# Performance work log

Measured on AMD Instinct MI355X. Metric: run time of the kernel, lower is better.

The kernel has to match this reference:

```python
"""Hybrid bidirectional encoder trunk (DEPTH layers) applied to two request batches with shared weights.

Inputs : x_prompt (BATCH, SEQ, D_MODEL), x_sample (DEC_BATCH, DEC_SEQ, D_MODEL), per-layer weights stacked on a
         leading DEPTH axis.
Outputs: (y_prompt (BATCH, SEQ, D_MODEL), y_sample (DEC_BATCH, DEC_SEQ, D_MODEL)).

Each layer:  x += 1/2 * SwiGLU(RMSNorm(x))
             h  = RMSNorm(x); one combined projection of h feeds four parallel token mixers
                  A dilated sliding-window attention (3 dilation groups, ALiBi, denominator-weighted merge)
                  B multi-head latent attention (low-rank KV, decoupled rotary key), dense bidirectional
                  C windowed grouped-query attention with per-head sink logit and ALiBi, banded blocks
                  D centred depthwise conv + bidirectional RG-LRU, GeLU gate
             each branch -> D_MODEL, merged by per-channel sigmoid gates from h, output projection, residual add
             x += 1/2 * SwiGLU(RMSNorm(x))
Final RMSNorm.
"""
import jax, jax.numpy as jnp
from jax import lax
import numpy as np

D_MODEL = 2048
BATCH = 8
SEQ = 2048
DEPTH = 2
DEC_BATCH = 8
DEC_SEQ = 4096

HEAD_DIM = 64
N_BRANCH = 4
DIL_CONFIGS = ((128, 1), (512, 4), (2048, 16))
N_DIL = 3
A_HEADS = 8
B_HEADS = 8
Q_LORA = 384
KV_LORA = 128
QK_NOPE = 64
QK_ROPE = 32
V_DIM = 64
ROPE_THETA = 10000.0
Q_BLOCK = 128
C_HEADS = 8
C_KV_HEADS = 2
C_RADIUS = 128
LRU_WIDTH = 512
LRU_BLOCKS = 8
LRU_BLOCK = 64
CONV_W = 4
CONV_PAD_L = 2
LRU_C = 8.0
D_FF = 5632
EPS = 1e-6
NEG = -1e30

A_COLS = 3 * N_DIL * A_HEADS * HEAD_DIM
B_COLS = Q_LORA + KV_LORA + QK_ROPE
C_COLS = (C_HEADS + 2 * C_KV_HEADS) * HEAD_DIM
D_COLS = 2 * LRU_WIDTH
G_COLS = N_BRANCH * D_MODEL
N_IN = A_COLS + B_COLS + C_COLS + D_COLS + G_COLS
SPLITS = (A_COLS, A_COLS + B_COLS, A_COLS + B_COLS + C_COLS, A_COLS + B_COLS + C_COLS + D_COLS)


def rms_norm(x, g):
    xf = x.astype(jnp.float32)
    y = xf * lax.rsqrt(jnp.mean(xf * xf, axis=-1, keepdims=True) + EPS)
    return (y * g.astype(jnp.float32)).astype(x.dtype)


def swiglu(x, w1, w3, w2):
    return (jax.nn.silu(x @ w1) * (x @ w3)) @ w2


def alibi_slopes(n):
    return jnp.asarray(2.0 ** (-8.0 * np.arange(1, n + 1) / n), dtype=jnp.float32)


def banded_attention(q, k, v, radius, step, slopes, sink=None):
    '''Bidirectional local attention over |t - s| <= radius (index units).
    q: (N, L, H, dh); k, v: (N, L, G, dh), query head h = g * (H // G) + r uses kv head g.
    Query blocks of size `radius` attend to the three neighbouring key blocks.
    ALiBi bias -slope_h * step * |t - s|; optional per-head sink logit joins the denominator.
    Returns outputs (N, L, H, dh) and log-sum-exp (N, L, H).'''
    n, length, h, dh = q.shape
    g = k.shape[2]
    rep = h // g
    blk = radius
    nb = -(-length // blk)
    pad = nb * blk - length
    qb = jnp.pad(q, ((0, 0), (0, pad), (0, 0), (0, 0))).reshape(n, nb, blk, g, rep, dh)
    kv_pad = ((0, 0), (blk, blk + pad), (0, 0), (0, 0))
    kb = jnp.pad(k, kv_pad).reshape(n, nb + 2, blk, g, dh)
    vb = jnp.pad(v, kv_pad).reshape(n, nb + 2, blk, g, dh)
    kw = jnp.concatenate([kb[:, :-2], kb[:, 1:-1], kb[:, 2:]], axis=2)
    vw = jnp.concatenate([vb[:, :-2], vb[:, 1:-1], vb[:, 2:]], axis=2)
    s = jnp.einsum('nbqgrd,nbkgd->nbgrqk', qb, kw).astype(jnp.float32) * (dh ** -0.5)
    rel = jnp.arange(3 * blk)[None, :] - blk - jnp.arange(blk)[:, None]
    kpos = jnp.arange(nb)[:, None] * blk + jnp.arange(3 * blk)[None, :] - blk
    mask = (jnp.abs(rel) <= radius)[None] & ((kpos >= 0) & (kpos < length))[:, None, :]
    bias = -slopes.reshape(g, rep)[:, :, None, None] * (step * jnp.abs(rel)).astype(jnp.float32)
    s = jnp.where(mask[None, :, None, None], s + bias[None, None], NEG)
    m = jnp.max(s, axis=-1)
    if sink is not None:
        sk = sink.astype(jnp.float32).reshape(g, rep)[None, None, :, :, None]
        m = jnp.maximum(m, sk)
    p = jnp.exp(s - m[..., None])
    l = jnp.sum(p, axis=-1)
    if sink is not None:
        l = l + jnp.exp(sk - m)
    o = jnp.einsum('nbgrqk,nbkgd->nbqgrd', p.astype(v.dtype), vw).astype(jnp.float32)
    o = (o / jnp.moveaxis(l, -1, 2)[..., None]).astype(v.dtype)
    lse = jnp.moveaxis(m + jnp.log(l), -1, 2)
    o = o.reshape(n, nb * blk, h, dh)[:, :length]
    lse = lse.reshape(n, nb * blk, h)[:, :length]
    return o, lse


def to_residue_classes(t, dil):
    b, s = t.shape[:2]
    return t.reshape(b, s // dil, dil, *t.shape[2:]).swapaxes(1, 2).reshape(b * dil, s // dil, *t.shape[2:])


def from_residue_classes(t, b, dil):
    sub = t.shape[1]
    return t.reshape(b, dil, sub, *t.shape[2:]).swapaxes(1, 2).reshape(b, sub * dil, *t.shape[2:])


def dilated_attention(pa):
    b, s = pa.shape[:2]
    qkv = pa.reshape(b, s, 3, N_DIL, A_HEADS, HEAD_DIM)
    slopes = alibi_slopes(A_HEADS)
    outs, lses = [], []
    for gi, (window, dil) in enumerate(DIL_CONFIGS):
        q = to_residue_classes(qkv[:, :, 0, gi], dil)
        k = to_residue_classes(qkv[:, :, 1, gi], dil)
        v = to_residue_classes(qkv[:, :, 2, gi], dil)
        o, lse = banded_attention(q, k, v, window // (2 * dil), dil, slopes)
        outs.append(from_residue_classes(o, b, dil).astype(jnp.float32))
        lses.append(from_residue_classes(lse, b, dil))
    alpha = jax.nn.softmax(jnp.stack(lses, axis=0), axis=0)
    out = jnp.sum(alpha[..., None] * jnp.stack(outs, axis=0), axis=0)
    return out.reshape(b, s, A_HEADS * HEAD_DIM).astype(pa.dtype)


def rope_tables(s):
    inv = ROPE_THETA ** (-jnp.arange(0, QK_ROPE, 2, dtype=jnp.float32) / QK_ROPE)
    ang = jnp.arange(s, dtype=jnp.float32)[:, None] * inv[None, :]
    return jnp.cos(ang), jnp.sin(ang)


def apply_rope(x, cos, sin):
    x1, x2 = jnp.split(x.astype(jnp.float32), 2, axis=-1)
    c, sn = cos[None, :, None, :], sin[None, :, None, :]
    return jnp.concatenate([x1 * c - x2 * sn, x1 * sn + x2 * c], axis=-1).astype(x.dtype)


def mla(pb, q_norm, w_uq, kv_norm, w_ukv):
    b, s = pb.shape[:2]
    cq = pb[..., :Q_LORA]
    ckv = pb[..., Q_LORA:Q_LORA + KV_LORA]
    kr = pb[..., Q_LORA + KV_LORA:]
    q = (rms_norm(cq, q_norm) @ w_uq).reshape(b, s, B_HEADS, QK_NOPE + QK_ROPE)
    kv = (rms_norm(ckv, kv_norm) @ w_ukv).reshape(b, s, B_HEADS, QK_NOPE + V_DIM)
    cos, sin = rope_tables(s)
    q_nope = q[..., :QK_NOPE]
    q_rope = apply_rope(q[..., QK_NOPE:], cos, sin)
    k_nope, v = kv[..., :QK_NOPE], kv[..., QK_NOPE:]
    k_rope = apply_rope(kr[:, :, None, :], cos, sin)[:, :, 0]
    scale = (QK_NOPE + QK_ROPE) ** -0.5
    nb = s // Q_BLOCK
    qn = q_nope.reshape(b, nb, Q_BLOCK, B_HEADS, QK_NOPE).swapaxes(0, 1)
    qr = q_rope.reshape(b, nb, Q_BLOCK, B_HEADS, QK_ROPE).swapaxes(0, 1)

    def query_block(args):
        qn_b, qr_b = args
        sc = (jnp.einsum('bqhd,bkhd->bhqk', qn_b, k_nope)
              + jnp.einsum('bqhr,bkr->bhqk', qr_b, k_rope)).astype(jnp.float32) * scale
        p = jax.nn.softmax(sc, axis=-1)
        return jnp.einsum('bhqk,bkhd->bqhd', p.astype(v.dtype), v)

    o = lax.map(query_block, (qn, qr))
    return o.swapaxes(0, 1).reshape(b, s, B_HEADS * V_DIM)


def windowed_gqa_sink(pc, sink):
    b, s = pc.shape[:2]
    q = pc[..., :C_HEADS * HEAD_DIM].reshape(b, s, C_HEADS, HEAD_DIM)
    k = pc[..., C_HEADS * HEAD_DIM:(C_HEADS + C_KV_HEADS) * HEAD_DIM].reshape(b, s, C_KV_HEADS, HEAD_DIM)
    v = pc[..., (C_HEADS + C_KV_HEADS) * HEAD_DIM:].reshape(b, s, C_KV_HEADS, HEAD_DIM)
    o, _ = banded_attention(q, k, v, C_RADIUS, 1, alibi_slopes(C_HEADS), sink)
    return o.reshape(b, s, C_HEADS * HEAD_DIM)


def lru_combine(c1, c2):
    a1, u1 = c1
    a2, u2 = c2
    return a1 * a2, a2 * u1 + u2


def rg_lru_scan(xc, w_a, b_a, w_x, b_x, lam, reverse):
    b, s, w = xc.shape
    xb = xc.reshape(b, s, LRU_BLOCKS, LRU_BLOCK)
    r = jax.nn.sigmoid(jnp.einsum('bsne,nef->bsnf', xb, w_a).reshape(b, s, w) + b_a)
    i = jax.nn.sigmoid(jnp.einsum('bsne,nef->bsnf', xb, w_x).reshape(b, s, w) + b_x)
    log_a = -LRU_C * r.astype(jnp.float32) * jax.nn.softplus(-lam.astype(jnp.float32))
    a = jnp.exp(log_a)
    u = jnp.sqrt(-jnp.expm1(2.0 * log_a)) * (i * xc).astype(jnp.float32)
    _, hs = lax.associative_scan(lru_combine, (a, u), reverse=reverse, axis=1)
    return hs


def recurrent_branch(pd, conv_w, conv_b, w_a, b_a, w_x, b_x, lam):
    s = pd.shape[1]
    xr, gate = pd[..., :LRU_WIDTH], pd[..., LRU_WIDTH:]
    xp = jnp.pad(xr, ((0, 0), (CONV_PAD_L, CONV_W - 1 - CONV_PAD_L), (0, 0)))
    xc = conv_b
    for tap in range(CONV_W):
        xc = xc + xp[:, tap:tap + s] * conv_w[tap]
    h = (rg_lru_scan(xc, w_a[0], b_a[0], w_x[0], b_x[0], lam[0], False)
         + rg_lru_scan(xc, w_a[1], b_a[1], w_x[1], b_x[1], lam[1], True))
    return h.astype(pd.dtype) * jax.nn.gelu(gate, approximate=True)


def trunk(x, ffn1_norm, ffn1_w1, ffn1_w3, ffn1_w2, mix_norm, w_in, mla_q_norm, mla_w_uq, mla_kv_norm,
          mla_w_ukv, lru_conv_w, lru_conv_b, lru_w_a, lru_b_a, lru_w_x, lru_b_x, lru_lambda, sink_logits,
          w_branch, w_out, ffn2_norm, ffn2_w1, ffn2_w3, ffn2_w2, final_norm):
    for l in range(DEPTH):
        x = x + 0.5 * swiglu(rms_norm(x, ffn1_norm[l]), ffn1_w1[l], ffn1_w3[l], ffn1_w2[l])
        h = rms_norm(x, mix_norm[l])
        pa, pb, pc, pd, pg = jnp.split(h @ w_in[l], SPLITS, axis=-1)
        branches = (
            dilated_attention(pa),
            mla(pb, mla_q_norm[l], mla_w_uq[l], mla_kv_norm[l], mla_w_ukv[l]),
            windowed_gqa_sink(pc, sink_logits[l]),
            recurrent_branch(pd, lru_conv_w[l], lru_conv_b[l], lru_w_a[l], lru_b_a[l], lru_w_x[l],
                             lru_b_x[l], lru_lambda[l]),
        )
        merged = None
        for nbr, y in enumerate(branches):
            gate = jax.nn.sigmoid(pg[..., nbr * D_MODEL:(nbr + 1) * D_MODEL])
            term = gate * (y @ w_branch[l, nbr])
            merged = term if nbr == 0 else merged + term
        x = x + merged @ w_out[l]
        x = x + 0.5 * swiglu(rms_norm(x, ffn2_norm[l]), ffn2_w1[l], ffn2_w3[l], ffn2_w2[l])
    return rms_norm(x, final_norm)


def setup_inputs(seed: int = 0) -> dict:
    key = jax.random.key(seed)
    ks = jax.random.split(key, 32)
    f32 = jnp.float32

    def nrm(k, shape, scale):
        return jax.random.normal(k, shape, f32) * scale

    def gain(k, shape):
        return 1.0 + 0.02 * jax.random.normal(k, shape, f32)

    L = DEPTH
    u = jax.random.uniform(ks[18], (L, 2, LRU_WIDTH), f32, 0.9, 0.999)
    return {
        'x_prompt': nrm(ks[0], (BATCH, SEQ, D_MODEL), 1.0),
        'x_sample': nrm(ks[1], (DEC_BATCH, DEC_SEQ, D_MODEL), 1.0),
        'ffn1_norm': gain(ks[2], (L, D_MODEL)),
        'ffn1_w1': nrm(ks[3], (L, D_MODEL, D_FF), D_MODEL ** -0.5),
        'ffn1_w3': nrm(ks[4], (L, D_MODEL, D_FF), D_MODEL ** -0.5),
        'ffn1_w2': nrm(ks[5], (L, D_FF, D_MODEL), D_FF ** -0.5),
        'mix_norm': gain(ks[6], (L, D_MODEL)),
        'w_in': nrm(ks[7], (L, D_MODEL, N_IN), D_MODEL ** -0.5),
        'mla_q_norm': gain(ks[8], (L, Q_LORA)),
        'mla_w_uq': nrm(ks[9], (L, Q_LORA, B_HEADS * (QK_NOPE + QK_ROPE)), Q_LORA ** -0.5),
        'mla_kv_norm': gain(ks[10], (L, KV_LORA)),
        'mla_w_ukv': nrm(ks[11], (L, KV_LORA, B_HEADS * (QK_NOPE + V_DIM)), KV_LORA ** -0.5),
        'lru_conv_w': nrm(ks[12], (L, CONV_W, LRU_WIDTH), CONV_W ** -0.5),
        'lru_conv_b': nrm(ks[13], (L, LRU_WIDTH), 0.05),
        'lru_w_a': nrm(ks[14], (L, 2, LRU_BLOCKS, LRU_BLOCK, LRU_BLOCK), LRU_BLOCK ** -0.5),
        'lru_b_a': nrm(ks[15], (L, 2, LRU_WIDTH), 0.1),
        'lru_w_x': nrm(ks[16], (L, 2, LRU_BLOCKS, LRU_BLOCK, LRU_BLOCK), LRU_BLOCK ** -0.5),
        'lru_b_x': nrm(ks[17], (L, 2, LRU_WIDTH), 0.1),
        'lru_lambda': jnp.log(u) - jnp.log1p(-u),
        'sink_logits': nrm(ks[19], (L, C_HEADS), 0.5),
        'w_branch': nrm(ks[20], (L, N_BRANCH, 512, D_MODEL), 512 ** -0.5),
        'w_out': nrm(ks[21], (L, D_MODEL, D_MODEL), D_MODEL ** -0.5),
        'ffn2_norm': gain(ks[22], (L, D_MODEL)),
        'ffn2_w1': nrm(ks[23], (L, D_MODEL, D_FF), D_MODEL ** -0.5),
        'ffn2_w3': nrm(ks[24], (L, D_MODEL, D_FF), D_MODEL ** -0.5),
        'ffn2_w2': nrm(ks[25], (L, D_FF, D_MODEL), D_FF ** -0.5),
        'final_norm': gain(ks[26], (D_MODEL,)),
    }


def reference(x_prompt, x_sample, ffn1_norm, ffn1_w1, ffn1_w3, ffn1_w2, mix_norm, w_in, mla_q_norm,
              mla_w_uq, mla_kv_norm, mla_w_ukv, lru_conv_w, lru_conv_b, lru_w_a, lru_b_a, lru_w_x, lru_b_x,
              lru_lambda, sink_logits, w_branch, w_out, ffn2_norm, ffn2_w1, ffn2_w3, ffn2_w2, final_norm):
    weights = (ffn1_norm, ffn1_w1, ffn1_w3, ffn1_w2, mix_norm, w_in, mla_q_norm, mla_w_uq, mla_kv_norm,
               mla_w_ukv, lru_conv_w, lru_conv_b, lru_w_a, lru_b_a, lru_w_x, lru_b_x, lru_lambda, sink_logits,
               w_branch, w_out, ffn2_norm, ffn2_w1, ffn2_w3, ffn2_w2, final_norm)
    y_prompt = trunk(x_prompt, *weights)
    y_sample = trunk(x_sample, *weights)
    return (y_prompt, y_sample)
```

## Files before the change

### kernel.hip

```cpp
#include <hip/hip_runtime.h>
#include <cstdio>
#include <cstdint>

#define DI __device__ __forceinline__
#define LAS __attribute__((address_space(3)))
#define GAS __attribute__((address_space(1)))

typedef unsigned short bf16_t;
typedef short bf16x8 __attribute__((ext_vector_type(8)));
typedef short s16x4 __attribute__((ext_vector_type(4)));
typedef float f32x4 __attribute__((ext_vector_type(4)));
typedef float f32x2 __attribute__((ext_vector_type(2)));
typedef float f32x16 __attribute__((ext_vector_type(16)));
typedef unsigned u32x4 __attribute__((ext_vector_type(4)));
typedef unsigned u32x2 __attribute__((ext_vector_type(2)));

typedef GAS float gf32; typedef GAS bf16_t gbf16; typedef GAS unsigned char gu8; typedef GAS f32x4 gf32x4; typedef GAS f32x2 gf32x2; typedef GAS u32x4 gu32x4; typedef GAS u32x2 gu32x2; typedef GAS bf16x8 gbf16x8;

constexpr int DM = 2048, DFF = 5632, DEPTH = 2;
constexpr int M_PROMPT = 8 * 2048, M_SAMPLE = 8 * 4096, MTOT = M_PROMPT + M_SAMPLE;
constexpr int MC = 8192;
constexpr int NCHUNK = MTOT / MC;
constexpr int N_IN = 15136;
constexpr int NPROJ = 7168, NGATE = 8192, NIN_PAD = NPROJ + NGATE;
constexpr int PC_AQ = 0, PC_AK = 1536, PC_AV = 3072, PC_CQ = 4608, PC_CKV = 4992, PC_KR = 5120, PC_C = 5376, PC_XR = 6144, PC_GT = 6656;
constexpr float EPS = 1e-6f;
constexpr float LOG2E = 1.4426950408889634f, LN2 = 0.6931471805599453f;

constexpr size_t MiB = 1u << 20;
constexpr size_t WS_CTL = 0, CTL_ZERO_BYTES = 1 * MiB;
constexpr size_t WS_ROPE = 1 * MiB;
constexpr size_t WS_SS = 2 * MiB;
constexpr size_t WS_WUP = 8 * MiB;
constexpr size_t WS_WDN = WS_WUP + 88 * MiB;
constexpr size_t WS_WIN = WS_WDN + 44 * MiB;
constexpr size_t WS_WBR = WS_WIN + 60 * MiB;
constexpr size_t WS_WOUT = WS_WBR + 8 * MiB;
constexpr size_t WS_WUQ = WS_WOUT + 8 * MiB;
constexpr size_t WS_WUKV = WS_WUQ + 1 * MiB;
constexpr size_t WS_WLRU = WS_WUKV + 1 * MiB;
constexpr size_t WS_XB = 220 * MiB;
constexpr size_t WS_BIG = 412 * MiB;
constexpr size_t WS_PROJ = WS_BIG;
constexpr size_t WS_G = WS_PROJ + 112 * MiB;
constexpr size_t WS_Y = WS_G + 128 * MiB;
constexpr size_t WS_MG = WS_Y + 32 * MiB;
constexpr size_t WS_QB = WS_MG + 32 * MiB;
constexpr size_t WS_KVB = WS_QB + 12 * MiB;
constexpr size_t WS_XC = WS_KVB + 16 * MiB;
constexpr size_t WS_AU = WS_XC + 8 * MiB;
constexpr size_t WS_OA = WS_AU + 64 * MiB;
constexpr size_t WS_LSE = WS_OA + 24 * MiB;
constexpr size_t WS_QSS = WS_LSE + 1 * MiB;
constexpr size_t WS_KSS = WS_QSS + 512 * 1024;
constexpr size_t WS_SUMF = WS_KSS + 512 * 1024;
constexpr size_t WS_SUMB = WS_SUMF + 1 * MiB;
constexpr size_t WS_CINF = WS_SUMB + 1 * MiB;
constexpr size_t WS_CINB = WS_CINF + 512 * 1024;
constexpr size_t WS_MIX_END = WS_CINB + 512 * 1024;
constexpr size_t WS_END = WS_BIG + 528 * MiB;
static_assert(WS_WLRU + 1 * MiB <= WS_XB && WS_XB + 192 * MiB <= WS_BIG && WS_MIX_END <= WS_END, "d_ws map");

constexpr int CW_BAR = 4096;

constexpr int RING_BYTES = 131072;
constexpr int LDSCTL_OFF = RING_BYTES, MISC_OFF = LDSCTL_OFF + 320;
constexpr int LDS_BYTES = 147456;
constexpr int NWAVES = 8, NTHREADS = 512;

typedef __attribute__((address_space(4))) const unsigned long long kargp_t;
DI unsigned long long ldk(int i) { kargp_t* ka = (kargp_t*)__builtin_amdgcn_kernarg_segment_ptr(); asm volatile("" : "+s"(ka)); return ka[i]; }
DI const gf32* kin(int i) { return (const gf32*)ldk(i); }
DI gf32* kout() { return (gf32*)ldk(27); }
DI gu8* kws() { return (gu8*)ldk(28); }
DI int ltid() { int t = threadIdx.x; asm volatile("" : "+v"(t)); return t; }
DI int lgrid() { int g = gridDim.x; asm volatile("" : "+s"(g)); return g; }
DI int lbid() { int b = blockIdx.x; asm volatile("" : "+s"(b)); return b; }
DI float bf2f(unsigned short b) { return __uint_as_float((unsigned)b << 16); }
DI unsigned f2bf(float f) { unsigned u = __float_as_uint(f); return (u + 0x7fffu + ((u >> 16) & 1u)) >> 16; }
DI unsigned pk2(float lo, float hi) { return f2bf(lo) | (f2bf(hi) << 16); }
DI void unpack8(const u32x4 w, float (&f)[8]) {
    f[0] = __uint_as_float(w.x << 16); f[1] = __uint_as_float(w.x & 0xffff0000u); f[2] = __uint_as_float(w.y << 16); f[3] = __uint_as_float(w.y & 0xffff0000u);
    f[4] = __uint_as_float(w.z << 16); f[5] = __uint_as_float(w.z & 0xffff0000u); f[6] = __uint_as_float(w.w << 16); f[7] = __uint_as_float(w.w & 0xffff0000u);
}
DI u32x4 pack8(const float (&o)[8]) { u32x4 w; w.x = pk2(o[0], o[1]); w.y = pk2(o[2], o[3]); w.z = pk2(o[4], o[5]); w.w = pk2(o[6], o[7]); return w; }
DI float sigmoidf_(float x) { return 1.f / (1.f + __expf(-x)); }
DI float wave_sum(float v) {
#pragma unroll
    for (int o = 1; o < 64; o <<= 1) v += __shfl_xor(v, o);
    return v;
}

namespace pg8 {
constexpr int BM = 256, BK = 64, HALF = 128, HTB = HALF * BK * 2, STAGE_BYTES = 8 * HTB, NXCD = 8, WGM = 8;
__host__ __device__ __forceinline__ int lds_byte(int r, int c) { const int st = (r >> 4) * 2 + (c >> 5), rr = r & 15, cc = c & 31, ob = rr * 64 + cc * 2; return st * 1024 + (ob ^ (((ob >> 9) & 1) << 5)); }
__host__ __device__ __forceinline__ void stage_rc(int b, int& R, int& C) { const int st = b / 1024, sb = b % 1024, swz = sb ^ (((sb >> 9) & 1) << 5); R = (st >> 1) * 16 + swz / 64; C = (st & 1) * 32 + (swz % 64) / 2; }
__host__ __device__ __forceinline__ int perm32(int rho) { const int n = rho >> 4, i = rho & 15; return 8 * (i >> 2) + 4 * n + (i & 3); }

DI void glds16s(unsigned voff, const void* sbase, unsigned lds_dst) { unsigned keep;
    asm volatile("s_mov_b32 %0, m0\n\ts_mov_b32 m0, %3\n\ts_nop 0\n\tglobal_load_lds_dwordx4 %1, %2\n\ts_mov_b32 m0, %0" : "=&s"(keep) : "v"(voff), "s"(sbase), "s"(lds_dst) : "memory"); }
struct Unit { int pm, pn; };
struct Gemm { const gbf16* A; const gbf16* Bt; int M, N, K, lda, ldb, apn_shift, apn_stride; };

struct StaticOrder {
    int nM, nN, nwg, G, c;
    DI void init(int M, int N, int G_, int c_) { nM = M / BM; nN = N / BM; nwg = nM * nN; G = G_; c = c_; }
    DI bool next(int i, Unit& u) const {
        const long L = (long)i * G + c; if (L >= nwg) return false;
        int wgid = (int)L; { const int q = nwg / NXCD, r = nwg % NXCD, xcd = wgid % NXCD, off = wgid / NXCD; wgid = (xcd < r ? xcd * (q + 1) : r * (q + 1) + (xcd - r) * q) + off; }
        const int nig = WGM * nN, gid = wgid / nig, fm = gid * WGM, gsz = (nM - fm) < WGM ? (nM - fm) : WGM;
        u.pm = fm + ((wgid % nig) % gsz); u.pn = (wgid % nig) / gsz; return true;
    }
};

template <class Epi, bool ALIGN_EPI>
DI void gemm_phase(LAS unsigned char* lds, const Gemm g, const StaticOrder& S, const Epi& E) {
    const int tid = ltid(), wid = __builtin_amdgcn_readfirstlane(tid >> 6), lane = tid & 63, wr = wid >> 2, wc = wid & 3, fr = lane & 15, fq = lane >> 4;
    const int nt = g.K / BK;
    unsigned voffA[2], voffB[2];
#pragma unroll
    for (int i = 0; i < 2; ++i) { int R, C; stage_rc(tid * 16 + i * 8192, R, C); const int Rb = Epi::PERM ? ((R & ~31) + perm32(R & 31)) : R;
        voffA[i] = (unsigned)(R * g.lda + C) * 2u; voffB[i] = (unsigned)(Rb * g.ldb + C) * 2u; }
    const size_t kstep = (size_t)(BK * 2);
    const size_t hstepA = (size_t)HALF * g.lda * 2, hstepB = (size_t)HALF * g.ldb * 2;
    const size_t tstepA = 2 * hstepA, tstepB = 2 * hstepB;
    const unsigned ldsw = (unsigned)wid * 1024u, lds32 = (unsigned)(uintptr_t)lds;
    const int aoff = lds_byte(wr * 64 + fr, fq * 8), boff = lds_byte(wc * 32 + fr, fq * 8);
#define PG8_UA(u) ((const char*)g.A + (size_t)(u).pm * tstepA + (size_t)(((u).pn >> g.apn_shift) * g.apn_stride) * 2)
#define PG8_UB(u) ((const char*)g.Bt + (size_t)(u).pn * tstepB)
#define PG8_SA(b, h) (((b) * 2 + (h)) * HTB)
#define PG8_SB(b, h) ((4 + (b) * 2 + (h)) * HTB)
#define PG8_STAGE(bufoff, gbase, voff) do { _Pragma("unroll") for (int _i = 0; _i < 2; ++_i) \
        glds16s((voff)[_i], (const void*)(gbase), lds32 + (unsigned)(bufoff) + ldsw + (unsigned)_i * 8192u); } while (0)
#define PG8_LDA(dst, b, h) do { _Pragma("unroll") for (int m = 0; m < 4; ++m) _Pragma("unroll") for (int k = 0; k < 2; ++k) dst[m][k] = *(const LAS bf16x8*)(lds + PG8_SA(b, h) + aoff + m * 2048 + k * 1024); } while (0)
#define PG8_LDB(dst, b, h) do { _Pragma("unroll") for (int n = 0; n < 2; ++n) _Pragma("unroll") for (int k = 0; k < 2; ++k) dst[n][k] = *(const LAS bf16x8*)(lds + PG8_SB(b, h) + boff + n * 2048 + k * 1024); } while (0)
#define PG8_MMA(ai, bj, At, Bt) do { __builtin_amdgcn_s_setprio(1); _Pragma("unroll") for (int m = 0; m < 4; ++m) _Pragma("unroll") for (int n = 0; n < 2; ++n) _Pragma("unroll") for (int k = 0; k < 2; ++k) \
        acc[ai][bj][m][n] = __builtin_amdgcn_mfma_f32_16x16x32_bf16(Bt[n][k], At[m][k], acc[ai][bj][m][n], 0, 0, 0); __builtin_amdgcn_s_setprio(0); } while (0)
#define PG8_WAIT_V(n) asm volatile("s_waitcnt vmcnt(" #n ")" ::: "memory")
#define PG8_WAIT_L(n) asm volatile("s_waitcnt lgkmcnt(" #n ")" ::: "memory")
#define PG8_BAR __builtin_amdgcn_s_barrier()
#define PG8_SCHED __builtin_amdgcn_sched_barrier(0)
    Unit cur, nxt; int ui = 0;
    if (!S.next(0, cur)) return;
    f32x4 acc[2][2][4][2];
#pragma unroll
    for (int a = 0; a < 2; ++a)
#pragma unroll
        for (int b = 0; b < 2; ++b)
#pragma unroll
            for (int m = 0; m < 4; ++m)
#pragma unroll
                for (int n = 0; n < 2; ++n) acc[a][b][m][n] = (f32x4){0.f, 0.f, 0.f, 0.f};
    bf16x8 At[4][2], B0[2][2], B1[2][2];
    const char* cA = PG8_UA(cur); const char* cB = PG8_UB(cur);
    PG8_STAGE(PG8_SB(0, 0), cB, voffB); PG8_STAGE(PG8_SB(0, 1), cB + hstepB, voffB); PG8_STAGE(PG8_SA(0, 0), cA, voffA); PG8_STAGE(PG8_SA(0, 1), cA + hstepA, voffA);
    if (wr == 1) PG8_BAR;
    PG8_WAIT_V(2); PG8_BAR;
    PG8_STAGE(PG8_SB(1, 0), cB + kstep, voffB); PG8_STAGE(PG8_SA(1, 0), cA + kstep, voffA); PG8_STAGE(PG8_SB(1, 1), cB + hstepB + kstep, voffB);
    PG8_WAIT_V(6); PG8_BAR;
    for (;;) {
        const bool has_next = S.next(ui + 1, nxt);
        const char* nA = has_next ? PG8_UA(nxt) : cA; const char* nB = has_next ? PG8_UB(nxt) : cB;
        for (int t = 0; t < nt; t += 2) {
            const bool last = (t == nt - 2);
            const char* a1 = cA + (size_t)(t + 1) * kstep;
            const char* a2 = last ? nA : cA + (size_t)(t + 2) * kstep; const char* b2 = last ? nB : cB + (size_t)(t + 2) * kstep;
            const char* a3 = a2 + kstep; const char* b3 = b2 + kstep;
            PG8_LDB(B0, 0, 0); PG8_LDB(B1, 0, 1); PG8_SCHED; PG8_LDA(At, 0, 0); PG8_STAGE(PG8_SA(1, 1), a1 + hstepA, voffA);
            PG8_WAIT_V(8); PG8_WAIT_L(0); PG8_BAR; PG8_MMA(0, 0, At, B0); PG8_MMA(0, 1, At, B1); PG8_BAR; PG8_SCHED;
            PG8_LDA(At, 0, 1); PG8_STAGE(PG8_SB(0, 0), b2, voffB); PG8_STAGE(PG8_SB(0, 1), b2 + hstepB, voffB); PG8_STAGE(PG8_SA(0, 0), a2, voffA);
            PG8_WAIT_V(8); PG8_WAIT_L(0); PG8_BAR; PG8_MMA(1, 0, At, B0); PG8_MMA(1, 1, At, B1); PG8_BAR; PG8_SCHED;
            PG8_LDB(B0, 1, 0); PG8_LDB(B1, 1, 1); PG8_SCHED; PG8_LDA(At, 1, 0); PG8_STAGE(PG8_SA(0, 1), a2 + hstepA, voffA);
            PG8_WAIT_V(8); PG8_WAIT_L(0); PG8_BAR; PG8_MMA(0, 0, At, B0); PG8_MMA(0, 1, At, B1); PG8_BAR; PG8_SCHED;
            PG8_LDA(At, 1, 1); PG8_STAGE(PG8_SB(1, 0), b3, voffB); PG8_STAGE(PG8_SB(1, 1), b3 + hstepB, voffB); PG8_STAGE(PG8_SA(1, 0), a3, voffA);
            PG8_WAIT_V(8); PG8_WAIT_L(0); PG8_BAR; PG8_MMA(1, 0, At, B0); PG8_MMA(1, 1, At, B1); PG8_BAR; PG8_SCHED;
            if constexpr (Epi::MID) { if (!last && ((t + 2) & 7) == 0) E.mid(acc, cur, (t + 2) >> 3, wr, wc, fr, fq); }
        }
        if constexpr (ALIGN_EPI) { if (wr == 0) PG8_BAR; }
        E(acc, cur, wr, wc, fr, fq);
        if (!has_next) break;
#pragma unroll
        for (int a = 0; a < 2; ++a)
#pragma unroll
            for (int b = 0; b < 2; ++b)
#pragma unroll
                for (int m = 0; m < 4; ++m)
#pragma unroll
                    for (int n = 0; n < 2; ++n) acc[a][b][m][n] = (f32x4){0.f, 0.f, 0.f, 0.f};
        cur = nxt; cA = nA; cB = nB; ++ui;
        if constexpr (ALIGN_EPI) { if (wr == 1) PG8_BAR; }
    }
    PG8_WAIT_V(0);
    if constexpr (!ALIGN_EPI) { if (wr == 0) PG8_BAR; }
    PG8_BAR;
#undef PG8_UA
#undef PG8_UB
#undef PG8_SA
#undef PG8_SB
#undef PG8_STAGE
#undef PG8_LDA
#undef PG8_LDB
#undef PG8_MMA
#undef PG8_WAIT_V
#undef PG8_WAIT_L
#undef PG8_BAR
#undef PG8_SCHED
}
}

namespace epi {
using pg8::Unit;
typedef const f32x4 (&AccC)[2][2][4][2];
typedef f32x4 (&AccM)[2][2][4][2];

DI void row_rstd32(const gf32* SS, int rowb, int fq, float invn, float (&rs)[2][4]) {
#pragma unroll
    for (int ai = 0; ai < 2; ++ai)
#pragma unroll
        for (int m = 0; m < 4; ++m) {
            const gf32x4* p = (const gf32x4*)(SS + (size_t)(rowb + ai * 128 + m * 16) * 32) + fq * 2;
            const f32x4 a = p[0], b = p[1];
            float s = ((a.x + a.y) + (a.z + a.w)) + ((b.x + b.y) + (b.z + b.w));
            s += __shfl_xor(s, 16); s += __shfl_xor(s, 32);
            rs[ai][m] = rsqrtf(s * invn + EPS);
        }
}
DI void rope8(float (&o)[8], const gf32* tab, int fq) {
    const f32x4 c0 = *(const gf32x4*)(tab + fq * 8), c1 = *(const gf32x4*)(tab + fq * 8 + 4);
    float a, b;
    a = o[0]; b = o[1]; o[0] = a * c0.x - b * c0.y; o[1] = a * c0.y + b * c0.x;
    a = o[2]; b = o[3]; o[2] = a * c0.z - b * c0.w; o[3] = a * c0.w + b * c0.z;
    a = o[4]; b = o[5]; o[4] = a * c1.x - b * c1.y; o[5] = a * c1.y + b * c1.x;
    a = o[6]; b = o[7]; o[6] = a * c1.z - b * c1.w; o[7] = a * c1.w + b * c1.z;
}

struct EpiSwiGLU {
    static constexpr bool PERM = true, MID = false;
    DI void operator()(AccC acc, const Unit& u, int wr, int wc, int fr, int fq) const {
        gu8* ws = kws(); gbf16* U = (gbf16*)(ws + WS_BIG); const gf32* SS = (const gf32*)(ws + WS_SS);
        const int rowb = u.pm * 256 + wr * 64 + fr; float rs[2][4]; row_rstd32(SS, rowb, fq, 1.f / (float)DM, rs);
        const int col = u.pn * 128 + wc * 32 + 8 * fq;
#pragma unroll
        for (int ai = 0; ai < 2; ++ai)
#pragma unroll
            for (int m = 0; m < 4; ++m) { const float r = rs[ai][m]; float o[8];
#pragma unroll
                for (int n = 0; n < 2; ++n)
#pragma unroll
                    for (int e = 0; e < 4; ++e) { const float a = acc[ai][0][m][n][e] * r, b = acc[ai][1][m][n][e] * r; o[4 * n + e] = a * b / (1.f + __expf(-a)); }
                *(gu32x4*)(U + (size_t)(rowb + ai * 128 + m * 16) * DFF + col) = pack8(o); }
    }
};

struct EpiResidual {
    static constexpr bool PERM = false, MID = false;
    int row0; float s;
    DI void operator()(AccC acc, const Unit& u, int wr, int wc, int fr, int fq) const {
        gu8* ws = kws(); gf32* X = kout(); gbf16* XB = (gbf16*)(ws + WS_XB); gf32* SS = (gf32*)(ws + WS_SS);
        const int rowb = row0 + u.pm * 256 + wr * 64 + fr, colb = u.pn * 256 + wc * 32 + 4 * fq;
#pragma unroll
        for (int ai = 0; ai < 2; ++ai)
#pragma unroll
            for (int m = 0; m < 4; ++m) { const int row = rowb + ai * 128 + m * 16; float ss = 0.f;
                gf32* xr = X + (size_t)row * DM + colb; gbf16* xb = XB + (size_t)row * DM + colb;
#pragma unroll
                for (int bj = 0; bj < 2; ++bj)
#pragma unroll
                    for (int n = 0; n < 2; ++n) { const int off = bj * 128 + n * 16; f32x4 x = *(const gf32x4*)(xr + off); x = x + acc[ai][bj][m][n] * s;
                        *(gf32x4*)(xr + off) = x; ss += (x.x * x.x + x.y * x.y) + (x.z * x.z + x.w * x.w);
                        u32x2 w; w.x = pk2(x.x, x.y); w.y = pk2(x.z, x.w); *(gu32x2*)(xb + off) = w; }
                ss += __shfl_xor(ss, 16); ss += __shfl_xor(ss, 32);
                if (fq == 0) SS[(size_t)row * 32 + u.pn * 4 + wc] = ss;
                asm volatile("" ::: "memory"); }
    }
};

struct EpiProj {
    static constexpr bool PERM = true, MID = false;
    int row0; int Lmask;
    DI void operator()(AccC acc, const Unit& u, int wr, int wc, int fr, int fq) const {
        gu8* ws = kws();
        const int rowb = u.pm * 256 + wr * 64 + fr; float rs[2][4]; row_rstd32((const gf32*)(ws + WS_SS) + (size_t)row0 * 32, rowb, fq, 1.f / (float)DM, rs);
        const int pn = u.pn, colin = wc * 32 + 8 * fq;
        if (pn >= 28) {
            gbf16* G = (gbf16*)(ws + WS_G);
#pragma unroll
            for (int ai = 0; ai < 2; ++ai)
#pragma unroll
                for (int m = 0; m < 4; ++m) { const int row = rowb + ai * 128 + m * 16; const float r = rs[ai][m];
#pragma unroll
                    for (int bj = 0; bj < 2; ++bj) { float o[8];
#pragma unroll
                        for (int n = 0; n < 2; ++n)
#pragma unroll
                            for (int e = 0; e < 4; ++e) o[4 * n + e] = sigmoidf_(acc[ai][bj][m][n][e] * r);
                        *(gu32x4*)(G + (size_t)row * NGATE + (pn - 28) * 256 + bj * 128 + colin) = pack8(o); } }
        } else {
            gbf16* PROJ = (gbf16*)(ws + WS_PROJ); gf32* QSS = (gf32*)(ws + WS_QSS); gf32* KSS = (gf32*)(ws + WS_KSS); const gf32* ROPE = (const gf32*)(ws + WS_ROPE);
            const float sc = (pn < 6 || pn == 21 || pn == 22) ? 0.125f * LOG2E : 1.f;
#pragma unroll
            for (int ai = 0; ai < 2; ++ai)
#pragma unroll
                for (int m = 0; m < 4; ++m) { const int row = rowb + ai * 128 + m * 16; const float r = rs[ai][m] * sc; float sq[2];
#pragma unroll
                    for (int bj = 0; bj < 2; ++bj) { float o[8]; float q = 0.f;
#pragma unroll
                        for (int n = 0; n < 2; ++n)
#pragma unroll
                            for (int e = 0; e < 4; ++e) { const float v = acc[ai][bj][m][n][e] * r; o[4 * n + e] = v; q += v * v; }
                        sq[bj] = q;
                        if (pn == 20 && bj == 0 && wc == 0) rope8(o, ROPE + (size_t)(row & Lmask) * 32, fq);
                        *(gu32x4*)(PROJ + (size_t)row * NPROJ + pn * 256 + bj * 128 + colin) = pack8(o); }
                    if (pn == 18 || pn == 19) {
                        float a = sq[0], b = sq[1];
                        a += __shfl_xor(a, 16); a += __shfl_xor(a, 32); b += __shfl_xor(b, 16); b += __shfl_xor(b, 32);
                        if (fq == 0) { if (pn == 18) QSS[(size_t)row * 8 + wc] = a + b; else { QSS[(size_t)row * 8 + 4 + wc] = a; KSS[(size_t)row * 4 + wc] = b; } }
                    } }
        }
    }
};

struct EpiMlaQ {
    static constexpr bool PERM = true, MID = false;
    int Lmask;
    DI void operator()(AccC acc, const Unit& u, int wr, int wc, int fr, int fq) const {
        gu8* ws = kws(); gbf16* QB = (gbf16*)(ws + WS_QB); const gf32* QSS = (const gf32*)(ws + WS_QSS); const gf32* ROPE = (const gf32*)(ws + WS_ROPE);
        const float scale = 0.10206207261596577f * LOG2E;
        const int rowb = u.pm * 256 + wr * 64 + fr, colin = u.pn * 256 + wc * 32 + 8 * fq;
#pragma unroll
        for (int ai = 0; ai < 2; ++ai)
#pragma unroll
            for (int m = 0; m < 4; ++m) { const int row = rowb + ai * 128 + m * 16;
                const f32x4 a = *(const gf32x4*)(QSS + (size_t)row * 8), b = *(const gf32x4*)(QSS + (size_t)row * 8 + 4);
                const float r = rsqrtf((((a.x + a.y) + (a.z + a.w)) + ((b.x + b.y) + (b.z + b.w))) * (1.f / 384.f) + EPS) * scale;
#pragma unroll
                for (int bj = 0; bj < 2; ++bj) { float o[8];
#pragma unroll
                    for (int n = 0; n < 2; ++n)
#pragma unroll
                        for (int e = 0; e < 4; ++e) o[4 * n + e] = acc[ai][bj][m][n][e] * r;
                    if (u.pn == 2) rope8(o, ROPE + (size_t)(row & Lmask) * 32, fq);
                    *(gu32x4*)(QB + (size_t)row * 768 + colin + bj * 128) = pack8(o); } }
    }
};
struct EpiMlaKV {
    static constexpr bool PERM = true, MID = false;
    DI void operator()(AccC acc, const Unit& u, int wr, int wc, int fr, int fq) const {
        gu8* ws = kws(); gbf16* KVB = (gbf16*)(ws + WS_KVB); const gf32* KSS = (const gf32*)(ws + WS_KSS);
        const int rowb = u.pm * 256 + wr * 64 + fr, colin = u.pn * 256 + wc * 32 + 8 * fq;
#pragma unroll
        for (int ai = 0; ai < 2; ++ai)
#pragma unroll
            for (int m = 0; m < 4; ++m) { const int row = rowb + ai * 128 + m * 16;
                const f32x4 a = *(const gf32x4*)(KSS + (size_t)row * 4);
                const float r = rsqrtf(((a.x + a.y) + (a.z + a.w)) * (1.f / 128.f) + EPS);
#pragma unroll
                for (int bj = 0; bj < 2; ++bj) { float o[8];
#pragma unroll
                    for (int n = 0; n < 2; ++n)
#pragma unroll
                        for (int e = 0; e < 4; ++e) o[4 * n + e] = acc[ai][bj][m][n][e] * r;
                    *(gu32x4*)(KVB + (size_t)row * 1024 + colin + bj * 128) = pack8(o); } }
    }
};
struct EpiLru {
    static constexpr bool PERM = true, MID = false;
    int layer;
    DI void operator()(AccC acc, const Unit& u, int wr, int wc, int fr, int fq) const {
        gu8* ws = kws(); gf32* AU = (gf32*)(ws + WS_AU); const gbf16* XC = (const gbf16*)(ws + WS_XC);
        const gf32* b_a = kin(15) + layer * 1024; const gf32* b_x = kin(17) + layer * 1024; const gf32* lam = kin(18) + layer * 1024;
        const int rowb = u.pm * 256 + wr * 64 + fr, ch0 = u.pn * 64 + wc * 16 + 4 * fq;
#pragma unroll
        for (int bj = 0; bj < 2; ++bj) {
            const f32x4 ba = *(const gf32x4*)(b_a + bj * 512 + ch0), bx = *(const gf32x4*)(b_x + bj * 512 + ch0), lm = *(const gf32x4*)(lam + bj * 512 + ch0);
            float sp[4];
#pragma unroll
            for (int e = 0; e < 4; ++e) sp[e] = -8.f * log1pf(__expf(-lm[e]));
#pragma unroll
            for (int ai = 0; ai < 2; ++ai)
#pragma unroll
                for (int m = 0; m < 4; ++m) { const int row = rowb + ai * 128 + m * 16;
                    const u32x2 xw = *(const gu32x2*)(XC + (size_t)row * 512 + ch0);
                    const float xc[4] = {__uint_as_float(xw.x << 16), __uint_as_float(xw.x & 0xffff0000u), __uint_as_float(xw.y << 16), __uint_as_float(xw.y & 0xffff0000u)};
                    float o[8];
#pragma unroll
                    for (int e = 0; e < 4; ++e) { const float pr = acc[ai][bj][m][e >> 1][(e & 1) * 2], pi = acc[ai][bj][m][e >> 1][(e & 1) * 2 + 1];
                        const float r = sigmoidf_(pr + ba[e]), ig = sigmoidf_(pi + bx[e]);
                        const float la = r * sp[e]; const float a1 = __expf(la); o[2 * e] = a1; o[2 * e + 1] = sqrtf(fmaxf(1.f - a1 * a1, 0.f)) * (ig * xc[e]); }
                    gf32* dst = AU + ((size_t)(row * 2 + bj) * 512 + ch0) * 2;
                    *(gf32x4*)dst = (f32x4){o[0], o[1], o[2], o[3]}; *(gf32x4*)(dst + 4) = (f32x4){o[4], o[5], o[6], o[7]};
                    asm volatile("" ::: "memory"); }
        }
    }
};
struct EpiBranch {
    static constexpr bool PERM = true, MID = true;
    DI void mid(AccM acc, const Unit& u, int b, int wr, int wc, int fr, int fq) const {
        const gbf16* G = (const gbf16*)(kws() + WS_G);
        const int rowb = u.pm * 256 + wr * 64 + fr, col = u.pn * 256 + wc * 32 + 8 * fq;
#pragma unroll
        for (int ai = 0; ai < 2; ++ai)
#pragma unroll
            for (int m = 0; m < 4; ++m) { const gbf16* gp = G + (size_t)(rowb + ai * 128 + m * 16) * NGATE + col;
#pragma unroll
                for (int bj = 0; bj < 2; ++bj) { const u32x4 w0 = *(const gu32x4*)(gp + (b - 1) * 2048 + bj * 128), w1 = *(const gu32x4*)(gp + b * 2048 + bj * 128);
                    float g0[8], g1[8]; unpack8(w0, g0); unpack8(w1, g1);
#pragma unroll
                    for (int n = 0; n < 2; ++n)
#pragma unroll
                        for (int e = 0; e < 4; ++e) acc[ai][bj][m][n][e] *= fmaxf(g0[4 * n + e], 1e-18f) * __builtin_amdgcn_rcpf(fmaxf(g1[4 * n + e], 1e-18f)); } }
    }
    DI void operator()(AccC acc, const Unit& u, int wr, int wc, int fr, int fq) const {
        gu8* ws = kws(); const gbf16* G = (const gbf16*)(ws + WS_G); gbf16* MG = (gbf16*)(ws + WS_MG);
        const int rowb = u.pm * 256 + wr * 64 + fr, col = u.pn * 256 + wc * 32 + 8 * fq;
#pragma unroll
        for (int ai = 0; ai < 2; ++ai)
#pragma unroll
            for (int m = 0; m < 4; ++m) { const int row = rowb + ai * 128 + m * 16;
#pragma unroll
                for (int bj = 0; bj < 2; ++bj) { const u32x4 w3 = *(const gu32x4*)(G + (size_t)row * NGATE + 3 * 2048 + col + bj * 128); float g3[8]; unpack8(w3, g3); float o[8];
#pragma unroll
                    for (int n = 0; n < 2; ++n)
#pragma unroll
                        for (int e = 0; e < 4; ++e) o[4 * n + e] = acc[ai][bj][m][n][e] * fmaxf(g3[4 * n + e], 1e-18f);
                    *(gu32x4*)(MG + (size_t)row * DM + col + bj * 128) = pack8(o); } }
    }
};
}

namespace att {
typedef short v4i16_t __attribute__((ext_vector_type(4)));
constexpr int KSTR64 = 144, KSTR96 = 208, VSTR = 192;
DI int crow(int r, int h) { return (r & 3) + 8 * (r >> 2) + 4 * h; }
DI s16x4 vtr(const LAS unsigned char* p) { return __builtin_bit_cast(s16x4, __builtin_amdgcn_ds_read_tr16_b64_v4i16((LAS v4i16_t*)p)); }
DI unsigned cvtpk(float lo, float hi) { typedef __bf16 bf2 __attribute__((ext_vector_type(2))); f32x2 v = {lo, hi}; bf2 b = __builtin_convertvector(v, bf2); return __builtin_bit_cast(unsigned, b); }

struct NoMask { DI float operator()(float s, int) const { return s; } };
struct BandMask {
    int kq; float slope2; int R;
    DI float operator()(float s, int koff) const { const int rel = kq + koff; const int ar = rel < 0 ? -rel : rel; return ar <= R ? s - slope2 * (float)ar : -1e30f; }
};

template <int NKS, int KSTR, class Mask>
DI void tile(const LAS unsigned char* kt, const LAS unsigned char* vt, const bf16x8 (&qf)[NKS], f32x16 (&o)[2], float& m, float& l, int lane, const Mask& mk) {
    const int r32 = lane & 31, h = lane >> 5;
    f32x16 s;
#pragma unroll
    for (int r = 0; r < 16; ++r) s[r] = 0.f;
    const LAS unsigned char* kp = kt + r32 * KSTR + h * 16;
#pragma unroll
    for (int ks = 0; ks < NKS; ++ks) { const bf16x8 kf = *(const LAS bf16x8*)(kp + ks * 32); s = __builtin_amdgcn_mfma_f32_32x32x16_bf16(kf, qf[ks], s, 0, 0, 0); }
    float tmax = -1e30f;
#pragma unroll
    for (int r = 0; r < 16; ++r) { s[r] = mk(s[r], crow(r, h)); tmax = fmaxf(tmax, s[r]); }
    tmax = fmaxf(tmax, __shfl_xor(tmax, 32));
    const float mnew = fmaxf(m, tmax);
    if (__any(mnew > m)) { const float al = __builtin_amdgcn_exp2f(m - mnew); l *= al;
#pragma unroll
        for (int r = 0; r < 16; ++r) { o[0][r] *= al; o[1][r] *= al; } }
    m = mnew;
    float p[16]; float ps = 0.f;
#pragma unroll
    for (int r = 0; r < 16; ++r) { p[r] = s[r] > -1e29f ? __builtin_amdgcn_exp2f(s[r] - mnew) : 0.f; ps += p[r]; }
    l += ps;
    bf16x8 pf[2];
#pragma unroll
    for (int st = 0; st < 2; ++st) { u32x4 w; w.x = cvtpk(p[8 * st], p[8 * st + 1]); w.y = cvtpk(p[8 * st + 2], p[8 * st + 3]); w.z = cvtpk(p[8 * st + 4], p[8 * st + 5]); w.w = cvtpk(p[8 * st + 6], p[8 * st + 7]);
        pf[st] = __builtin_bit_cast(bf16x8, w); }
    const int i16 = lane & 15, q4 = i16 >> 2, p4 = i16 & 3, g1 = (lane >> 4) & 1;
    const LAS unsigned char* vp = vt + (4 * h + q4) * VSTR + g1 * 32 + p4 * 8;
#pragma unroll
    for (int db = 0; db < 2; ++db)
#pragma unroll
        for (int st = 0; st < 2; ++st) {
            const s16x4 lo = vtr(vp + (16 * st) * VSTR + db * 64), hi = vtr(vp + (16 * st + 8) * VSTR + db * 64);
            const bf16x8 vf = (bf16x8){lo[0], lo[1], lo[2], lo[3], hi[0], hi[1], hi[2], hi[3]};
            o[db] = __builtin_amdgcn_mfma_f32_32x32x16_bf16(vf, pf[st], o[db], 0, 0, 0);
        }
}
DI void store_o(const f32x16 (&o)[2], float inv, gbf16* Orow, int h) {
#pragma unroll
    for (int db = 0; db < 2; ++db)
#pragma unroll
        for (int g4 = 0; g4 < 4; ++g4) { u32x2 w; w.x = pk2(o[db][4 * g4] * inv, o[db][4 * g4 + 1] * inv); w.y = pk2(o[db][4 * g4 + 2] * inv, o[db][4 * g4 + 3] * inv);
            *(gu32x2*)(Orow + 32 * db + 8 * g4 + 4 * h) = w; }
}

template <int R, bool SINK>
DI void banded_unit(LAS unsigned char* lds, const gbf16* Kp, const gbf16* Vp, size_t rs, int w0, int w1, bool active, const gbf16* Qp, int qw, float slope2, float sink2,
                    gbf16* Op, size_t ors, gf32* Lp, size_t lrs) {
    constexpr int VOFF = 384 * KSTR64;
    const int tid = ltid(), lane = tid & 63, r32 = lane & 31, h = lane >> 5;
    const int nrow = w1 - w0;
    for (int idx = tid; idx < nrow * 8; idx += NTHREADS) { const int i = idx >> 3, c = idx & 7;
        const u32x4 kv = *(const gu32x4*)(Kp + (size_t)(w0 + i) * rs + c * 8); const u32x4 vv = *(const gu32x4*)(Vp + (size_t)(w0 + i) * rs + c * 8);
        *(LAS u32x4*)(lds + i * KSTR64 + c * 16) = kv; *(LAS u32x4*)(lds + VOFF + i * VSTR + c * 16) = vv; }
    __syncthreads();
    if (active) {
        bf16x8 qf[4];
        const gbf16* qrow = Qp + (size_t)(qw + r32) * rs;
#pragma unroll
        for (int ks = 0; ks < 4; ++ks) qf[ks] = *(const gbf16x8*)(qrow + 16 * ks + 8 * h);
        f32x16 o[2];
#pragma unroll
        for (int r = 0; r < 16; ++r) { o[0][r] = 0.f; o[1][r] = 0.f; }
        float m = -1e30f, l = 0.f;
        int k0 = qw - R; if (k0 < w0) k0 = w0; int k1 = qw + 32 + R; if (k1 > w1) k1 = w1;
        for (int kt = k0; kt < k1; kt += 32) {
            BandMask mk; mk.kq = kt - (qw + r32); mk.slope2 = slope2; mk.R = R;
            tile<4, KSTR64, BandMask>(lds + (kt - w0) * KSTR64, lds + VOFF + (kt - w0) * VSTR, qf, o, m, l, lane, mk);
        }
        l += __shfl_xor(l, 32);
        if (SINK) l += __builtin_amdgcn_exp2f(sink2 - m);
        const float inv = 1.f / l;
        store_o(o, inv, Op + (size_t)(qw + r32) * ors, h);
        if (Lp != nullptr && h == 0) Lp[(size_t)(qw + r32) * lrs] = (m + __builtin_amdgcn_logf(l)) * LN2;
    }
    __syncthreads();
}

DI void mla_unit(LAS unsigned char* lds, const gbf16* Kn, const gbf16* Kr, const gbf16* Vp, int L, const gbf16* Qn, const gbf16* Qr, gbf16* Op) {
    constexpr int BUF = 128 * KSTR96 + 128 * VSTR, VOFF = 128 * KSTR96;
    const int tid = ltid(), lane = tid & 63, r32 = lane & 31, h = lane >> 5, wid = tid >> 6;
    bf16x8 qf[6];
    { const gbf16* qn = Qn + (size_t)(wid * 32 + r32) * 768; const gbf16* qr = Qr + (size_t)(wid * 32 + r32) * 768;
#pragma unroll
      for (int ks = 0; ks < 4; ++ks) qf[ks] = *(const gbf16x8*)(qn + 16 * ks + 8 * h);
#pragma unroll
      for (int ks = 0; ks < 2; ++ks) qf[4 + ks] = *(const gbf16x8*)(qr + 16 * ks + 8 * h); }
    f32x16 o[2];
#pragma unroll
    for (int r = 0; r < 16; ++r) { o[0][r] = 0.f; o[1][r] = 0.f; }
    float m = -1e30f, l = 0.f;
    u32x4 pre[5];
    const int ns = L / 128;
#define MLA_LOAD(st) do { _Pragma("unroll") for (int j = 0; j < 5; ++j) { const int idx = tid + NTHREADS * j, row = idx / 20, c = idx % 20; const size_t key = (size_t)(st) * 128 + row; \
        const gbf16* src = c < 8 ? Kn + key * 1024 + c * 8 : (c < 12 ? Kr + key * NPROJ + (c - 8) * 8 : Vp + key * 1024 + (c - 12) * 8); pre[j] = *(const gu32x4*)src; } } while (0)
#define MLA_WRITE(b) do { _Pragma("unroll") for (int j = 0; j < 5; ++j) { const int idx = tid + NTHREADS * j, row = idx / 20, c = idx % 20; \
        LAS unsigned char* dst = lds + (b) * BUF + (c < 12 ? row * KSTR96 + c * 16 : VOFF + row * VSTR + (c - 12) * 16); *(LAS u32x4*)dst = pre[j]; } } while (0)
    MLA_LOAD(0); MLA_WRITE(0);
    __syncthreads();
    for (int st = 0; st < ns; ++st) {
        const int b = st & 1;
        if (st + 1 < ns) MLA_LOAD(st + 1);
#pragma unroll 1
        for (int j = 0; j < 4; ++j) tile<6, KSTR96, NoMask>(lds + b * BUF + j * 32 * KSTR96, lds + b * BUF + VOFF + j * 32 * VSTR, qf, o, m, l, lane, NoMask());
        if (st + 1 < ns) MLA_WRITE(b ^ 1);
        __syncthreads();
    }
#undef MLA_LOAD
#undef MLA_WRITE
    l += __shfl_xor(l, 32);
    store_o(o, 1.f / l, Op + (size_t)(wid * 32 + r32) * DM, h);
}
}

#define XB_TMO      128
#define XB_XCNT(j)  (256  + 64 * (j))
#define XB_XSUB(j)  (1280 + 64 * (j))
#define XB_XGEN(j)  (2304 + 64 * (j))
#define XB_TOP      3328
#define XB_TOPGEN   3392
#define XCD_BAR_WORDS 3456
#define XB_SPIN_CAP (1u << 20)

DI unsigned xb_ld(unsigned* p)              { return __hip_atomic_load(p, __ATOMIC_RELAXED, __HIP_MEMORY_SCOPE_AGENT); }
DI unsigned xb_add(unsigned* p, unsigned v) { return __hip_atomic_fetch_add(p, v, __ATOMIC_RELAXED, __HIP_MEMORY_SCOPE_AGENT); }
DI unsigned xb_xcc_id() { return (unsigned)__builtin_amdgcn_s_getreg((3 << 11) | 20) & 0xFu; }
#define XB_SPIN(cond, bar) do { unsigned _sp = 0; while (cond) { __builtin_amdgcn_s_sleep(1); \
    if ((++_sp & 255u) == 0u) { if (xb_ld(&(bar)[XB_TMO])) break; if (_sp > XB_SPIN_CAP) { atomicAdd(&(bar)[XB_TMO], 1u); break; } } } } while (0)

struct XcdBarrier { unsigned* bar; unsigned x; volatile LAS unsigned* st; };

DI XcdBarrier xcd_barrier_post(unsigned* bar, volatile LAS unsigned* st) {
    XcdBarrier b; b.bar = bar; b.x = xb_xcc_id(); b.st = st;
    if (threadIdx.x == 0) (void)xb_add(&bar[XB_XCNT(b.x)], 1u);
    return b;
}
DI void xcd_barrier_complete(unsigned* bar, unsigned x, unsigned& nloc, unsigned& nx) {
    const unsigned G = gridDim.x * gridDim.y * gridDim.z;
    unsigned sum, cnt, mine, sp = 0u;
    for (;;) {
        sum = 0u; cnt = 0u; mine = 0u;
#pragma unroll
        for (unsigned j = 0; j < 16; ++j) { const unsigned c = xb_ld(&bar[XB_XCNT(j)]); sum += c; cnt += (c > 0u) ? 1u : 0u; mine = (j == x) ? c : mine; }
        if (sum == G) break;
        __builtin_amdgcn_s_sleep(1);
        if ((++sp & 255u) == 0u) { if (xb_ld(&bar[XB_TMO])) break; if (sp > XB_SPIN_CAP) { atomicAdd(&bar[XB_TMO], 1u); break; } }
    }
    nloc = mine > 0u ? mine : 1u; nx = cnt > 0u ? cnt : 1u;
}
DI void xcd_barrier(const XcdBarrier& b) {
    asm volatile("s_waitcnt vmcnt(0)" ::: "memory");
    __syncthreads();
    if (threadIdx.x == 0) {
        unsigned* bar = b.bar;
        __builtin_amdgcn_s_waitcnt(0);
        unsigned nloc = b.st[0], nx = b.st[1];
        if (nloc == 0u) { xcd_barrier_complete(bar, b.x, nloc, nx); b.st[0] = nloc; b.st[1] = nx; }
        const unsigned old = xb_add(&bar[XB_XSUB(b.x)], 1u);
        const unsigned gen = old / nloc;
        if (old + 1u == (gen + 1u) * nloc) {
            __builtin_amdgcn_fence(__ATOMIC_RELEASE, "agent");
            asm volatile("s_waitcnt vmcnt(0)" ::: "memory");
            const unsigned og = xb_add(&bar[XB_TOP], 1u);
            const unsigned tg = og / nx;
            if (og + 1u == (tg + 1u) * nx) xb_add(&bar[XB_TOPGEN], 1u);
            else XB_SPIN(xb_ld(&bar[XB_TOPGEN]) == tg, bar);
            __builtin_amdgcn_fence(__ATOMIC_ACQUIRE, "agent");
            xb_add(&bar[XB_XGEN(b.x)], 1u);
            asm volatile("s_waitcnt vmcnt(0)" ::: "memory");
        } else {
            XB_SPIN(xb_ld(&bar[XB_XGEN(b.x)]) == gen, bar);
            __builtin_amdgcn_fence(__ATOMIC_ACQUIRE, "agent");
            asm volatile("s_waitcnt vmcnt(0)" ::: "memory");
        }
    }
    __syncthreads();
}

template <class Src>
DI void conv_item(const Src src, gbf16* WT, int K, int nblk, int item, LAS float* scr, int lane) {
    const int kb = item / nblk, nb = item % nblk, k0 = 64 * kb, n0 = 32 * nb;
#pragma unroll 8
    for (int i = 0; i < 32; ++i) { const int kk = 2 * i + (lane >> 5); scr[kk * 33 + (lane & 31)] = src(k0 + kk, n0 + (lane & 31)); }
    asm volatile("s_waitcnt lgkmcnt(0)" ::: "memory");
    const int c = lane & 7;
#pragma unroll
    for (int j = 0; j < 4; ++j) { const int n = (lane >> 3) + 8 * j; const LAS float* s = scr + (8 * c) * 33 + n;
        u32x4 o; o.x = pk2(s[0 * 33], s[1 * 33]); o.y = pk2(s[2 * 33], s[3 * 33]); o.z = pk2(s[4 * 33], s[5 * 33]); o.w = pk2(s[6 * 33], s[7 * 33]);
        *(gu32x4*)(WT + (size_t)(n0 + n) * K + k0 + 8 * c) = o; }
    asm volatile("s_waitcnt lgkmcnt(0)" ::: "memory");
}
struct SrcUp { const gf32* w1; const gf32* w3; const gf32* g;
    DI float operator()(int k, int n) const { const int j = (n >> 8) * 128 + (n & 127); const uintptr_t d = (uintptr_t)w3 - (uintptr_t)w1;
        const gf32* w = (const gf32*)((uintptr_t)w1 + ((n & 128) ? d : (uintptr_t)0)); return w[(size_t)k * DFF + j] * g[k]; } };
struct SrcPlain { const gf32* w; int N;
    DI float operator()(int k, int n) const { return w[(size_t)k * N + n]; } };
struct SrcIn { const gf32* w; const gf32* g;
    DI float operator()(int k, int n) const {
        int s;
        if (n < 5120) s = n;
        else if (n < 5152) { const int j = n - 5120; s = 5120 + (j >> 1) + 16 * (j & 1); }
        else if (n < 5376) s = -1;
        else if (n < 6144) s = 5152 + (n - 5376);
        else if (n < 7168) s = 5920 + (n - 6144);
        else s = 6944 + (n - 7168);
        return s < 0 ? 0.f : w[(size_t)k * N_IN + s] * g[k]; } };
struct SrcUq { const gf32* w; const gf32* g;
    DI float operator()(int k, int n) const { int s; if (n < 512) s = (n >> 6) * 96 + (n & 63); else { const int j = n - 512, hh = j >> 5, jj = j & 31; s = hh * 96 + 64 + (jj >> 1) + 16 * (jj & 1); }
        return w[(size_t)k * 768 + s] * g[k]; } };
struct SrcUkv { const gf32* w; const gf32* g;
    DI float operator()(int k, int n) const { if (k >= 128) return 0.f; const int s = (n < 512) ? (n >> 6) * 128 + (n & 63) : ((n - 512) >> 6) * 128 + 64 + (n & 63);
        return w[(size_t)k * 1024 + s] * g[k]; } };
struct SrcLru { const gf32* wa; const gf32* wx;
    DI float operator()(int k, int n) const { const int b = n >> 8, dir = (n >> 7) & 1, e = (n & 127) >> 1, jq = k >> 6, ei = k & 63; if (jq != (b & 3)) return 0.f;
        const uintptr_t d = (uintptr_t)wx - (uintptr_t)wa; const gf32* w = (const gf32*)((uintptr_t)wa + ((n & 1) ? d : (uintptr_t)0)); return w[((size_t)(dir * 8 + b) * 64 + ei) * 64 + e]; } };
struct SrcBr { const gf32* w;
    DI float operator()(int k, int n) const { return w[(size_t)k * DM + n]; } };

#ifndef PH_P0
#define PH_P0 1
#endif
#ifndef PH_WCONV
#define PH_WCONV 1
#endif
#ifndef PH_M1
#define PH_M1 1
#endif
#ifndef PH_M2A
#define PH_M2A 1
#endif
#ifndef PH_M2B
#define PH_M2B 1
#endif
#ifndef PH_M2C
#define PH_M2C 1
#endif
#ifndef PH_M3
#define PH_M3 1
#endif
#ifndef PH_MX
#define PH_MX 1
#endif
#ifndef PH_S1
#define PH_S1 1
#endif
#ifndef PH_MY
#define PH_MY 1
#endif
#ifndef PH_S2
#define PH_S2 1
#endif
#ifndef PH_MZ
#define PH_MZ 1
#endif
#ifndef PH_S3
#define PH_S3 1
#endif
#ifndef PH_MERGE
#define PH_MERGE 1
#endif
#ifndef PH_M7
#define PH_M7 1
#endif
#ifndef PH_M8
#define PH_M8 1
#endif
#ifndef PH_UP
#define PH_UP 1
#endif
#ifndef PH_DN
#define PH_DN 1
#endif
#ifndef PH_FIN
#define PH_FIN 1
#endif
struct Params { const float* in[27]; float* out; unsigned char* ws; };

#define GRID_BAR() do { XcdBarrier bar_; bar_.bar = (unsigned*)(kws() + WS_CTL) + CW_BAR; bar_.x = xb_xcc_id(); bar_.st = (volatile LAS unsigned*)(lds + MISC_OFF) + 8; xcd_barrier(bar_); } while (0)

__global__ void __launch_bounds__(NTHREADS, 2) trunk_fwd(Params P) {
    extern __shared__ __attribute__((aligned(16))) unsigned char lds_raw[];
    LAS unsigned char* lds = (LAS unsigned char*)lds_raw;
    (void)P;
    {
        const int tid = ltid();
        for (int u = tid; u < (LDS_BYTES - LDSCTL_OFF) / 4; u += NTHREADS) ((LAS unsigned*)(lds + LDSCTL_OFF))[u] = 0u;
        __syncthreads();
        (void)xcd_barrier_post((unsigned*)(kws() + WS_CTL) + CW_BAR, (volatile LAS unsigned*)(lds + MISC_OFF) + 8);
    }

#if PH_P0
    {
        const int tid = ltid(), lane = tid & 63, wave = tid >> 6, G = lgrid(), bid = lbid();
        gu8* ws = kws(); gf32* X = kout(); gbf16* XB = (gbf16*)(ws + WS_XB); gf32* SS = (gf32*)(ws + WS_SS); gf32* ROPE = (gf32*)(ws + WS_ROPE);
        const gf32* xp = kin(0); const gf32* xs = kin(1);
        for (int i = bid * NTHREADS + tid; i < 4096 * 16; i += G * NTHREADS) { const int pos = i >> 4, j = i & 15;
            const float inv = __builtin_amdgcn_exp2f(-(float)j * (13.287712379549449f / 16.f));
            const float ang = (float)pos * inv;
            double rev = (double)ang * 0.15915494309189535; rev -= (double)(long long)rev;
            ROPE[2 * i] = __builtin_amdgcn_cosf((float)rev); ROPE[2 * i + 1] = __builtin_amdgcn_sinf((float)rev); }
        for (int r = bid * NWAVES + wave; r < MTOT; r += G * NWAVES) {
            const gf32* src = (r < M_PROMPT) ? xp + (size_t)r * DM : xs + (size_t)(r - M_PROMPT) * DM;
            const gf32x4* xr = (const gf32x4*)src + lane; f32x4 v[8]; float s = 0.f;
#pragma unroll
            for (int j = 0; j < 8; ++j) { v[j] = xr[64 * j]; s += (v[j].x * v[j].x + v[j].y * v[j].y) + (v[j].z * v[j].z + v[j].w * v[j].w); }
            s = wave_sum(s);
            gf32x4* xo = (gf32x4*)(X + (size_t)r * DM) + lane; gu32x2* bo = (gu32x2*)(XB + (size_t)r * DM) + lane;
#pragma unroll
            for (int j = 0; j < 8; ++j) { xo[64 * j] = v[j]; u32x2 w; w.x = pk2(v[j].x, v[j].y); w.y = pk2(v[j].z, v[j].w); bo[64 * j] = w; }
            if (lane < 32) SS[(size_t)r * 32 + lane] = (lane == 0) ? s : 0.f;
        }
    }
#endif

#pragma unroll 1
    for (int layer = 0; layer < DEPTH; ++layer) {
#if PH_WCONV
        {
            const int tid = ltid(), lane = tid & 63, wave = tid >> 6, G = lgrid(), bid = lbid();
            LAS float* scr = (LAS float*)(lds + wave * 16384);
            gu8* ws = kws();
            const size_t wsz = (size_t)DM * DFF;
            constexpr int I_UP = (DM / 64) * (11264 / 32), I_DN = (DFF / 64) * (DM / 32), I_IN = (DM / 64) * (NIN_PAD / 32), I_SQ = (DM / 64) * (DM / 32);
            constexpr int I_UQ = (384 / 64) * (768 / 32), I_UKV = (256 / 64) * (1024 / 32), I_LRU = (256 / 64) * (2048 / 32);
            constexpr int NITEMS = 2 * I_UP + 2 * I_DN + I_IN + 2 * I_SQ + I_UQ + I_UKV + I_LRU;
#pragma unroll 1
            for (int it = bid * NWAVES + wave; it < NITEMS; it += G * NWAVES) {
                int r = it;
                if (r < I_UP) { const SrcUp s{kin(3) + layer * wsz, kin(4) + layer * wsz, kin(2) + layer * DM}; conv_item(s, (gbf16*)(ws + WS_WUP), DM, 11264 / 32, r, scr, lane); continue; } r -= I_UP;
                if (r < I_UP) { const SrcUp s{kin(23) + layer * wsz, kin(24) + layer * wsz, kin(22) + layer * DM}; conv_item(s, (gbf16*)(ws + WS_WUP) + (size_t)11264 * DM, DM, 11264 / 32, r, scr, lane); continue; } r -= I_UP;
                if (r < I_DN) { const SrcPlain s{kin(5) + layer * wsz, DM}; conv_item(s, (gbf16*)(ws + WS_WDN), DFF, DM / 32, r, scr, lane); continue; } r -= I_DN;
                if (r < I_DN) { const SrcPlain s{kin(25) + layer * wsz, DM}; conv_item(s, (gbf16*)(ws + WS_WDN) + (size_t)DM * DFF, DFF, DM / 32, r, scr, lane); continue; } r -= I_DN;
                if (r < I_IN) { const SrcIn s{kin(7) + (size_t)layer * DM * N_IN, kin(6) + layer * DM}; conv_item(s, (gbf16*)(ws + WS_WIN), DM, NIN_PAD / 32, r, scr, lane); continue; } r -= I_IN;
                if (r < I_SQ) { const SrcBr s{kin(20) + (size_t)layer * 4 * 512 * DM}; conv_item(s, (gbf16*)(ws + WS_WBR), DM, DM / 32, r, scr, lane); continue; } r -= I_SQ;
                if (r < I_SQ) { const SrcPlain s{kin(21) + (size_t)layer * DM * DM, DM}; conv_item(s, (gbf16*)(ws + WS_WOUT), DM, DM / 32, r, scr, lane); continue; } r -= I_SQ;
                if (r < I_UQ) { const SrcUq s{kin(9) + (size_t)layer * 384 * 768, kin(8) + layer * 384}; conv_item(s, (gbf16*)(ws + WS_WUQ), 384, 768 / 32, r, scr, lane); continue; } r -= I_UQ;
                if (r < I_UKV) { const SrcUkv s{kin(11) + (size_t)layer * 128 * 1024, kin(10) + layer * 128}; conv_item(s, (gbf16*)(ws + WS_WUKV), 256, 1024 / 32, r, scr, lane); continue; } r -= I_UKV;
                { const SrcLru s{kin(14) + (size_t)layer * 2 * 8 * 64 * 64, kin(16) + (size_t)layer * 2 * 8 * 64 * 64}; conv_item(s, (gbf16*)(ws + WS_WLRU), 256, 2048 / 32, r, scr, lane); }
            }
        }
#endif
        GRID_BAR();

#pragma unroll 1
        for (int f = 0; f < 2; ++f) {
            if (f == 1) {
#pragma unroll 1
                for (int ch = 0; ch < NCHUNK; ++ch) {
                    const int row0 = ch * MC; const int L = (row0 < M_PROMPT) ? 2048 : 4096; const int nseq = MC / L;
#if PH_M1
                    {
                        gu8* ws = kws();
                        pg8::Gemm g{(const gbf16*)(ws + WS_XB) + (size_t)row0 * DM, (const gbf16*)(ws + WS_WIN), MC, NIN_PAD, DM, DM, DM, 0, 0}; pg8::StaticOrder S; S.init(MC, NIN_PAD, lgrid(), lbid());
                        epi::EpiProj E{row0, L - 1};
                        pg8::gemm_phase<epi::EpiProj, true>(lds, g, S, E);
                    }
#endif
                    GRID_BAR();
                    {
#if PH_M2A
                        {
                            const int tid = ltid(), G = lgrid(), bid = lbid();
                            gu8* ws = kws(); const gbf16* PROJ = (const gbf16*)(ws + WS_PROJ); gbf16* XC = (gbf16*)(ws + WS_XC);
                            const gf32* cw = kin(12) + layer * 4 * 512; const gf32* cb = kin(13) + layer * 512;
                            for (int idx = bid * NTHREADS + tid; idx < MC * 64; idx += G * NTHREADS) { const int row = idx >> 6, c8 = (idx & 63) * 8, pos = row & (L - 1);
                                float a[8];
                                { const f32x4 b0 = *(const gf32x4*)(cb + c8), b1 = *(const gf32x4*)(cb + c8 + 4); a[0] = b0.x; a[1] = b0.y; a[2] = b0.z; a[3] = b0.w; a[4] = b1.x; a[5] = b1.y; a[6] = b1.z; a[7] = b1.w; }
#pragma unroll
                                for (int tap = 0; tap < 4; ++tap) { const int p2 = pos + tap - 2; if (p2 >= 0 && p2 < L) {
                                    const u32x4 xw = *(const gu32x4*)(PROJ + (size_t)(row + tap - 2) * NPROJ + PC_XR + c8); float xv[8]; unpack8(xw, xv);
                                    const f32x4 w0 = *(const gf32x4*)(cw + tap * 512 + c8), w1 = *(const gf32x4*)(cw + tap * 512 + c8 + 4);
                                    a[0] += xv[0] * w0.x; a[1] += xv[1] * w0.y; a[2] += xv[2] * w0.z; a[3] += xv[3] * w0.w; a[4] += xv[4] * w1.x; a[5] += xv[5] * w1.y; a[6] += xv[6] * w1.z; a[7] += xv[7] * w1.w; } }
                                *(gu32x4*)(XC + (size_t)row * 512 + c8) = pack8(a); }
                        }
#endif
#if PH_M2B
                        {
                            gu8* ws = kws();
                            pg8::Gemm g{(const gbf16*)(ws + WS_PROJ) + PC_CQ, (const gbf16*)(ws + WS_WUQ), MC, 768, 384, NPROJ, 384, 0, 0}; pg8::StaticOrder S; S.init(MC, 768, lgrid(), lbid());
                            epi::EpiMlaQ E{L - 1};
                            pg8::gemm_phase<epi::EpiMlaQ, true>(lds, g, S, E);
                        }
#endif
#if PH_M2C
                        {
                            gu8* ws = kws();
                            pg8::Gemm g{(const gbf16*)(ws + WS_PROJ) + PC_CKV, (const gbf16*)(ws + WS_WUKV), MC, 1024, 256, NPROJ, 256, 0, 0}; pg8::StaticOrder S; S.init(MC, 1024, lgrid(), (lbid() + 160) % lgrid());
                            epi::EpiMlaKV E{};
                            pg8::gemm_phase<epi::EpiMlaKV, true>(lds, g, S, E);
                        }
#endif
                    }
                    GRID_BAR();
#if PH_M3
                    {
                        gu8* ws = kws();
                        pg8::Gemm g{(const gbf16*)(ws + WS_XC), (const gbf16*)(ws + WS_WLRU), MC, 2048, 256, 512, 256, 2, 256}; pg8::StaticOrder S; S.init(MC, 2048, lgrid(), lbid());
                        epi::EpiLru E{layer};
                        pg8::gemm_phase<epi::EpiLru, true>(lds, g, S, E);
                    }
#endif
                    GRID_BAR();
#if PH_MX
                    {
                        const int G = lgrid(), bid = lbid();
                        gu8* ws = kws(); const gbf16* PROJ = (const gbf16*)(ws + WS_PROJ); const gbf16* KVB = (const gbf16*)(ws + WS_KVB); const gbf16* QB = (const gbf16*)(ws + WS_QB); gbf16* Y = (gbf16*)(ws + WS_Y);
                        const int nqb = L / 256, nunits = nseq * 8 * nqb;
#pragma unroll 1
                        for (int ui = bid; ui < nunits; ui += G) { const int qb = ui % nqb, hd = (ui / nqb) & 7, sq = ui / (nqb * 8);
                            const size_t srow = (size_t)sq * L, qrow = srow + (size_t)qb * 256;
                            att::mla_unit(lds, KVB + srow * 1024 + hd * 64, PROJ + srow * NPROJ + PC_KR, KVB + srow * 1024 + 512 + hd * 64, L,
                                          QB + qrow * 768 + hd * 64, QB + qrow * 768 + 512 + hd * 32, Y + qrow * DM + 512 + hd * 64);
                            __syncthreads(); }
                    }
#endif
#if PH_S1
                    {
                        const int tid = ltid(), G = lgrid(), bid = lbid();
                        gu8* ws = kws(); const gf32x2* AU2 = (const gf32x2*)(ws + WS_AU); gf32x2* SUMF = (gf32x2*)(ws + WS_SUMF); gf32x2* SUMB = (gf32x2*)(ws + WS_SUMB);
                        for (int idx = bid * NTHREADS + tid; idx < (MC / 32) * 512; idx += G * NTHREADS) { const int c = idx & 511, blk = idx >> 9;
                            const gf32x2* au = AU2 + (size_t)blk * 32 * 1024 + c;
                            float Pf = 1.f, Hf = 0.f, Pb = 1.f, Hb = 0.f;
#pragma unroll 8
                            for (int t = 0; t < 32; ++t) { const f32x2 v = au[(size_t)t * 1024]; Hf = v.x * Hf + v.y; Pf *= v.x; }
#pragma unroll 8
                            for (int t = 31; t >= 0; --t) { const f32x2 v = au[(size_t)t * 1024 + 512]; Hb = v.x * Hb + v.y; Pb *= v.x; }
                            SUMF[idx] = (f32x2){Pf, Hf}; SUMB[idx] = (f32x2){Pb, Hb}; }
                    }
#endif
                    GRID_BAR();
#if PH_MY
                    {
                        const int tid = ltid(), wave = __builtin_amdgcn_readfirstlane(tid >> 6), G = lgrid(), bid = lbid();
                        gu8* ws = kws(); const gbf16* PROJ = (const gbf16*)(ws + WS_PROJ); gbf16* OA = (gbf16*)(ws + WS_OA); gf32* LSE = (gf32*)(ws + WS_LSE);
                        int ubase = 0;
#pragma unroll 1
                        for (int gi = 0; gi < 3; ++gi) {
                            const int dil = (gi == 0) ? 1 : (gi == 1 ? 4 : 16); const int Lv = L / dil; const int QBR = Lv < 256 ? Lv : 256; const int nqb = Lv / QBR, nvs = nseq * dil;
                            const int nun = 8 * nvs * nqb;
                            int first = (bid - ubase) % G; if (first < 0) first += G;
#pragma unroll 1
                            for (int ui = first; ui < nun; ui += G) { const int qb = ui % nqb, vs = (ui / nqb) % nvs, hd = ui / (nqb * nvs); const int sq = vs / dil, res = vs % dil;
                                const size_t base = (size_t)sq * L + res;
                                const int q0 = qb * QBR; int w0 = q0 - 64; if (w0 < 0) w0 = 0; int w1 = q0 + QBR + 64; if (w1 > Lv) w1 = Lv;
                                const int qw = q0 + wave * 32; const bool active = wave * 32 < QBR;
                                att::banded_unit<64, false>(lds, PROJ + base * NPROJ + PC_AK + gi * 512 + hd * 64, PROJ + base * NPROJ + PC_AV + gi * 512 + hd * 64, (size_t)dil * NPROJ, w0, w1, active,
                                                            PROJ + base * NPROJ + PC_AQ + gi * 512 + hd * 64, qw, exp2f(-(float)(hd + 1)) * (float)dil * LOG2E, 0.f,
                                                            OA + ((size_t)gi * MC + base) * 512 + hd * 64, (size_t)dil * 512, LSE + ((size_t)gi * MC + base) * 8 + hd, (size_t)dil * 8); }
                            ubase += nun;
                        }
                    }
#endif
#if PH_S2
                    {
                        const int tid = ltid(), lane = tid & 63, wave = tid >> 6, G = lgrid(), bid = lbid();
                        gu8* ws = kws();
                        const int NC = L / 32, cpl = NC / 64, nitems = nseq * 2 * 512;
                        for (int it = bid * NWAVES + wave; it < nitems; it += G * NWAVES) { const int c = it & 511, dir = (it >> 9) & 1, sq = it >> 10;
                            const gf32x2* sum = (const gf32x2*)(ws + (dir ? WS_SUMB : WS_SUMF)) + (size_t)sq * NC * 512 + c; gf32* cin = (gf32*)(ws + (dir ? WS_CINB : WS_CINF)) + (size_t)sq * NC * 512 + c;
                            const int kA = cpl * lane, tA = dir ? NC - 1 - kA : kA, tB = dir ? tA - 1 : tA + 1;
                            const f32x2 e0 = sum[(size_t)tA * 512]; f32x2 e1 = (f32x2){1.f, 0.f}; if (cpl == 2) e1 = sum[(size_t)tB * 512];
                            float Ep = e1.x * e0.x, Eh = e1.x * e0.y + e1.y;
#pragma unroll
                            for (int off = 1; off < 64; off <<= 1) { const float pp = __shfl_up(Ep, off), hp = __shfl_up(Eh, off); if (lane >= off) { Eh = Ep * hp + Eh; Ep = Ep * pp; } }
                            float xh = __shfl_up(Eh, 1); if (lane == 0) xh = 0.f;
                            cin[(size_t)tA * 512] = xh;
                            if (cpl == 2) cin[(size_t)tB * 512] = e0.x * xh + e0.y; }
                    }
#endif
                    GRID_BAR();
#if PH_MZ
                    {
                        const int tid = ltid(), wave = __builtin_amdgcn_readfirstlane(tid >> 6), G = lgrid(), bid = lbid();
                        gu8* ws = kws(); const gbf16* PROJ = (const gbf16*)(ws + WS_PROJ); gbf16* Y = (gbf16*)(ws + WS_Y);
                        const int nqb = L / 64, nunits = nseq * 2 * nqb;
                        const gf32* sink = kin(19) + layer * 8;
#pragma unroll 1
                        for (int ui = bid; ui < nunits; ui += G) { const int qb = ui % nqb, kvh = (ui / nqb) & 1, sq = ui / (nqb * 2);
                            const size_t base = (size_t)sq * L; const int q0 = qb * 64; int w0 = q0 - 128; if (w0 < 0) w0 = 0; int w1 = q0 + 64 + 128; if (w1 > L) w1 = L;
                            const int qh = kvh * 4 + (wave >> 1), qw = q0 + (wave & 1) * 32;
                            att::banded_unit<128, true>(lds, PROJ + base * NPROJ + PC_C + 512 + kvh * 64, PROJ + base * NPROJ + PC_C + 640 + kvh * 64, (size_t)NPROJ, w0, w1, true,
                                                        PROJ + base * NPROJ + PC_C + qh * 64, qw, exp2f(-(float)(qh + 1)) * LOG2E, sink[qh] * LOG2E,
                                                        Y + base * DM + 1024 + qh * 64, (size_t)DM, nullptr, 0); }
                    }
#endif
#if PH_S3
                    {
                        const int tid = ltid(), G = lgrid(), bid = lbid();
                        gu8* ws = kws(); const gbf16* PROJ = (const gbf16*)(ws + WS_PROJ); gbf16* Y = (gbf16*)(ws + WS_Y);
                        const gf32x2* AU2 = (const gf32x2*)(ws + WS_AU); const gf32* CINF = (const gf32*)(ws + WS_CINF); const gf32* CINB = (const gf32*)(ws + WS_CINB);
                        for (int idx = bid * NTHREADS + tid; idx < (MC / 32) * 512; idx += G * NTHREADS) { const int c = idx & 511, blk = idx >> 9;
                            const gf32x2* au = AU2 + (size_t)blk * 32 * 1024 + c;
                            float hf[32]; float hcur = CINF[idx];
#pragma unroll
                            for (int t = 0; t < 32; ++t) { const f32x2 v = au[(size_t)t * 1024]; hcur = v.x * hcur + v.y; hf[t] = hcur; }
                            hcur = CINB[idx];
#pragma unroll
                            for (int t = 31; t >= 0; --t) { const f32x2 v = au[(size_t)t * 1024 + 512]; hcur = v.x * hcur + v.y;
                                const size_t row = (size_t)blk * 32 + t; const float gx = bf2f(PROJ[row * NPROJ + PC_GT + c]);
                                const float ge = 0.5f * gx * (1.f + tanhf(0.7978845608028654f * (gx + 0.044715f * gx * gx * gx)));
                                Y[row * DM + 1536 + c] = (bf16_t)f2bf((hf[t] + hcur) * ge); } }
                    }
#endif
#if PH_MERGE
                    {
                        const int tid = ltid(), G = lgrid(), bid = lbid();
                        gu8* ws = kws(); gbf16* Y = (gbf16*)(ws + WS_Y); const gbf16* OA = (const gbf16*)(ws + WS_OA); const gf32* LSE = (const gf32*)(ws + WS_LSE);
                        for (int idx = bid * NTHREADS + tid; idx < MC * 64; idx += G * NTHREADS) { const int row = idx >> 6, hd = (idx >> 3) & 7, c8 = (idx & 63) * 8;
                            const float l0 = LSE[(size_t)row * 8 + hd], l1 = LSE[((size_t)MC + row) * 8 + hd], l2 = LSE[((size_t)2 * MC + row) * 8 + hd];
                            const float mx = fmaxf(l0, fmaxf(l1, l2)); float e0 = __expf(l0 - mx), e1 = __expf(l1 - mx), e2 = __expf(l2 - mx); const float inv = 1.f / (e0 + e1 + e2); e0 *= inv; e1 *= inv; e2 *= inv;
                            float a0[8], a1[8], a2[8]; unpack8(*(const gu32x4*)(OA + (size_t)row * 512 + c8), a0); unpack8(*(const gu32x4*)(OA + ((size_t)MC + row) * 512 + c8), a1); unpack8(*(const gu32x4*)(OA + ((size_t)2 * MC + row) * 512 + c8), a2);
                            float o[8];
#pragma unroll
                            for (int e = 0; e < 8; ++e) o[e] = e0 * a0[e] + e1 * a1[e] + e2 * a2[e];
                            *(gu32x4*)(Y + (size_t)row * DM + c8) = pack8(o); }
                    }
#endif
                    GRID_BAR();
#if PH_M7
                    {
                        gu8* ws = kws();
                        pg8::Gemm g{(const gbf16*)(ws + WS_Y), (const gbf16*)(ws + WS_WBR), MC, DM, DM, DM, DM, 0, 0}; pg8::StaticOrder S; S.init(MC, DM, lgrid(), lbid());
                        epi::EpiBranch E{};
                        pg8::gemm_phase<epi::EpiBranch, true>(lds, g, S, E);
                    }
#endif
                    GRID_BAR();
#if PH_M8
                    {
                        gu8* ws = kws();
                        pg8::Gemm g{(const gbf16*)(ws + WS_MG), (const gbf16*)(ws + WS_WOUT), MC, DM, DM, DM, DM, 0, 0}; pg8::StaticOrder S; S.init(MC, DM, lgrid(), lbid());
                        epi::EpiResidual E{row0, 1.0f};
                        pg8::gemm_phase<epi::EpiResidual, true>(lds, g, S, E);
                    }
#endif
                    GRID_BAR();
                }
            }
#if PH_UP
            {
                gu8* ws = kws();
                pg8::Gemm g{(const gbf16*)(ws + WS_XB), (const gbf16*)(ws + WS_WUP) + (size_t)f * 11264 * DM, MTOT, 11264, DM, DM, DM, 0, 0}; pg8::StaticOrder S; S.init(MTOT, 11264, lgrid(), lbid());
                epi::EpiSwiGLU E{};
                pg8::gemm_phase<epi::EpiSwiGLU, true>(lds, g, S, E);
            }
#endif
            GRID_BAR();
#if PH_DN
            {
                gu8* ws = kws();
                pg8::Gemm g{(const gbf16*)(ws + WS_BIG), (const gbf16*)(ws + WS_WDN) + (size_t)f * DM * DFF, MTOT, DM, DFF, DFF, DFF, 0, 0}; pg8::StaticOrder S; S.init(MTOT, DM, lgrid(), lbid());
                epi::EpiResidual E{0, 0.5f};
                pg8::gemm_phase<epi::EpiResidual, true>(lds, g, S, E);
            }
#endif
            GRID_BAR();
        }
    }
#if PH_FIN
    {
        const int tid = ltid(), lane = tid & 63, wave = tid >> 6, G = lgrid(), bid = lbid();
        gu8* ws = kws(); gf32* X = kout(); const gf32* SS = (const gf32*)(ws + WS_SS);
        const gf32* gn = kin(26);
        const unsigned tmo = __hip_atomic_load((unsigned*)(ws + WS_CTL) + CW_BAR + XB_TMO, __ATOMIC_RELAXED, __HIP_MEMORY_SCOPE_AGENT);
        for (int r = bid * NWAVES + wave; r < MTOT; r += G * NWAVES) {
            float s = (lane < 32) ? SS[(size_t)r * 32 + lane] : 0.f; s = wave_sum(s);
            float rstd = rsqrtf(s * (1.f / (float)DM) + EPS); if (tmo != 0u) rstd = __builtin_nanf("");
            gf32x4* xo = (gf32x4*)(X + (size_t)r * DM) + lane; const gf32x4* gp = (const gf32x4*)gn + lane;
#pragma unroll
            for (int j = 0; j < 8; ++j) { const f32x4 v = xo[64 * j], gg = gp[64 * j]; xo[64 * j] = v * rstd * gg; }
        }
    }
#endif
}

extern "C" void kernel_launch(void* const* d_in, const int* in_sizes, int n_in, void* d_out, int out_size, void* d_ws, size_t ws_size, hipStream_t stream) {
    static int grid = 0;
    if (grid == 0) {
        if (n_in != 27 || out_size != MTOT * DM || ws_size < WS_END) { fprintf(stderr, "kernel_launch: unexpected problem (n_in %d, out %d, ws %zu, need %zu); nothing launched\n", n_in, out_size, ws_size, (size_t)WS_END); grid = -1; return; }
        int dev = 0, cus = 0, per_cu = 0;
        if (hipGetDevice(&dev) != hipSuccess || hipDeviceGetAttribute(&cus, hipDeviceAttributeMultiprocessorCount, dev) != hipSuccess) { grid = -1; return; }
        if (hipFuncSetAttribute((const void*)trunk_fwd, hipFuncAttributeMaxDynamicSharedMemorySize, LDS_BYTES) != hipSuccess) { fprintf(stderr, "kernel_launch: hipFuncSetAttribute failed\n"); grid = -1; return; }
        if (hipOccupancyMaxActiveBlocksPerMultiprocessor(&per_cu, (const void*)trunk_fwd, NTHREADS, LDS_BYTES) != hipSuccess || per_cu < 1) { fprintf(stderr, "kernel_launch: occupancy query reports %d\n", per_cu); }
        (void)hipGetLastError();
        grid = cus;
    }
    if (grid < 0) return;
    (void)in_sizes;
    if (hipMemsetAsync((char*)d_ws + WS_CTL, 0, CTL_ZERO_BYTES, stream) != hipSuccess) return;
    Params p{};
    for (int i = 0; i < 27; ++i) p.in[i] = (const float*)d_in[i];
    p.out = (float*)d_out; p.ws = (unsigned char*)d_ws;
    hipLaunchKernelGGL(trunk_fwd, dim3(grid), dim3(NTHREADS), LDS_BYTES, stream, p);
}
```

Before: 24.33 ms.

## Double mixer chunk size, split input projection, and reschedule mixer phases to cut barriers

The mixer chunk size is doubled so there are fewer chunks and grid barriers, and the workspace layout is reorganised to hold the larger buffers, with some of them aliased. The input projection is split so the conv-input column slice is computed first, letting the depthwise conv run alongside the rest of the projection. The LRU cross-chunk carry scan (S2) is removed; S3 now recomputes each chunk's carry-in by serially folding the preceding chunk summaries, and the mixer phases are regrouped to drop barriers. Sigmoid now uses hardware exp2 and reciprocal, and REP_* debug repeat loops are added that default to 1. The serial carry recompute adds work that grows with sequence length, and the aliased buffers rely on the new phase ordering being correct.

```diff
diff --git a/kernel.hip b/kernel.hip
--- a/kernel.hip
+++ b/kernel.hip
@@ -19,7 +19,7 @@
 
 constexpr int DM = 2048, DFF = 5632, DEPTH = 2;
 constexpr int M_PROMPT = 8 * 2048, M_SAMPLE = 8 * 4096, MTOT = M_PROMPT + M_SAMPLE;
-constexpr int MC = 8192;
+constexpr int MC = 16384;
 constexpr int NCHUNK = MTOT / MC;
 constexpr int N_IN = 15136;
 constexpr int NPROJ = 7168, NGATE = 8192, NIN_PAD = NPROJ + NGATE;
@@ -42,24 +42,22 @@
 constexpr size_t WS_XB = 220 * MiB;
 constexpr size_t WS_BIG = 412 * MiB;
 constexpr size_t WS_PROJ = WS_BIG;
-constexpr size_t WS_G = WS_PROJ + 112 * MiB;
-constexpr size_t WS_Y = WS_G + 128 * MiB;
-constexpr size_t WS_MG = WS_Y + 32 * MiB;
-constexpr size_t WS_QB = WS_MG + 32 * MiB;
-constexpr size_t WS_KVB = WS_QB + 12 * MiB;
-constexpr size_t WS_XC = WS_KVB + 16 * MiB;
-constexpr size_t WS_AU = WS_XC + 8 * MiB;
-constexpr size_t WS_OA = WS_AU + 64 * MiB;
-constexpr size_t WS_LSE = WS_OA + 24 * MiB;
-constexpr size_t WS_QSS = WS_LSE + 1 * MiB;
+constexpr size_t WS_MG = WS_PROJ;
+constexpr size_t WS_G = WS_PROJ + 224 * MiB;
+constexpr size_t WS_Y = WS_G + 256 * MiB;
+constexpr size_t WS_XC = WS_Y;
+constexpr size_t WS_QB = WS_Y + 64 * MiB;
+constexpr size_t WS_KVB = WS_QB + 24 * MiB;
+constexpr size_t WS_AU = WS_KVB + 32 * MiB;
+constexpr size_t WS_OA = WS_AU + 128 * MiB;
+constexpr size_t WS_LSE = WS_OA + 48 * MiB;
+constexpr size_t WS_QSS = WS_LSE + 2 * MiB;
 constexpr size_t WS_KSS = WS_QSS + 512 * 1024;
 constexpr size_t WS_SUMF = WS_KSS + 512 * 1024;
-constexpr size_t WS_SUMB = WS_SUMF + 1 * MiB;
-constexpr size_t WS_CINF = WS_SUMB + 1 * MiB;
-constexpr size_t WS_CINB = WS_CINF + 512 * 1024;
-constexpr size_t WS_MIX_END = WS_CINB + 512 * 1024;
-constexpr size_t WS_END = WS_BIG + 528 * MiB;
-static_assert(WS_WLRU + 1 * MiB <= WS_XB && WS_XB + 192 * MiB <= WS_BIG && WS_MIX_END <= WS_END, "d_ws map");
+constexpr size_t WS_SUMB = WS_SUMF + 2 * MiB;
+constexpr size_t WS_MIX_END = WS_SUMB + 2 * MiB;
+constexpr size_t WS_END = WS_MIX_END;
+static_assert(WS_WLRU + 1 * MiB <= WS_XB && WS_XB + 192 * MiB <= WS_BIG && WS_BIG + 528 * MiB <= WS_MIX_END && WS_END <= 1216 * MiB, "d_ws map");
 
 constexpr int CW_BAR = 4096;
 
@@ -84,7 +82,7 @@
     f[4] = __uint_as_float(w.z << 16); f[5] = __uint_as_float(w.z & 0xffff0000u); f[6] = __uint_as_float(w.w << 16); f[7] = __uint_as_float(w.w & 0xffff0000u);
 }
 DI u32x4 pack8(const float (&o)[8]) { u32x4 w; w.x = pk2(o[0], o[1]); w.y = pk2(o[2], o[3]); w.z = pk2(o[4], o[5]); w.w = pk2(o[6], o[7]); return w; }
-DI float sigmoidf_(float x) { return 1.f / (1.f + __expf(-x)); }
+DI float sigmoidf_(float x) { return __builtin_amdgcn_rcpf(1.f + __builtin_amdgcn_exp2f(x * -LOG2E)); }
 DI float wave_sum(float v) {
 #pragma unroll
     for (int o = 1; o < 64; o <<= 1) v += __shfl_xor(v, o);
@@ -103,13 +101,13 @@
 struct Gemm { const gbf16* A; const gbf16* Bt; int M, N, K, lda, ldb, apn_shift, apn_stride; };
 
 struct StaticOrder {
-    int nM, nN, nwg, G, c;
-    DI void init(int M, int N, int G_, int c_) { nM = M / BM; nN = N / BM; nwg = nM * nN; G = G_; c = c_; }
+    int nM, nN, nwg, G, c, pn0, skip_from, skip_by;
+    DI void init(int M, int N, int G_, int c_, int pn0_ = 0, int skip_from_ = 1 << 30, int skip_by_ = 0) { nM = M / BM; nN = N / BM; nwg = nM * nN; G = G_; c = c_; pn0 = pn0_; skip_from = skip_from_; skip_by = skip_by_; }
     DI bool next(int i, Unit& u) const {
         const long L = (long)i * G + c; if (L >= nwg) return false;
         int wgid = (int)L; { const int q = nwg / NXCD, r = nwg % NXCD, xcd = wgid % NXCD, off = wgid / NXCD; wgid = (xcd < r ? xcd * (q + 1) : r * (q + 1) + (xcd - r) * q) + off; }
         const int nig = WGM * nN, gid = wgid / nig, fm = gid * WGM, gsz = (nM - fm) < WGM ? (nM - fm) : WGM;
-        u.pm = fm + ((wgid % nig) % gsz); u.pn = (wgid % nig) / gsz; return true;
+        u.pm = fm + ((wgid % nig) % gsz); int pn = pn0 + (wgid % nig) / gsz; if (pn >= skip_from) pn += skip_by; u.pn = pn; return true;
     }
 };
 
@@ -247,7 +245,7 @@
 #pragma unroll
                 for (int n = 0; n < 2; ++n)
 #pragma unroll
-                    for (int e = 0; e < 4; ++e) { const float a = acc[ai][0][m][n][e] * r, b = acc[ai][1][m][n][e] * r; o[4 * n + e] = a * b / (1.f + __expf(-a)); }
+                    for (int e = 0; e < 4; ++e) { const float a = acc[ai][0][m][n][e] * r, b = acc[ai][1][m][n][e] * r; o[4 * n + e] = a * b * __builtin_amdgcn_rcpf(1.f + __builtin_amdgcn_exp2f(a * -LOG2E)); }
                 *(gu32x4*)(U + (size_t)(rowb + ai * 128 + m * 16) * DFF + col) = pack8(o); }
     }
 };
@@ -716,6 +714,60 @@
 #ifndef PH_FIN
 #define PH_FIN 1
 #endif
+#ifndef REP_P0
+#define REP_P0 1
+#endif
+#ifndef REP_WCONV
+#define REP_WCONV 1
+#endif
+#ifndef REP_M1
+#define REP_M1 1
+#endif
+#ifndef REP_M2A
+#define REP_M2A 1
+#endif
+#ifndef REP_M2B
+#define REP_M2B 1
+#endif
+#ifndef REP_M2C
+#define REP_M2C 1
+#endif
+#ifndef REP_M3
+#define REP_M3 1
+#endif
+#ifndef REP_MX
+#define REP_MX 1
+#endif
+#ifndef REP_S1
+#define REP_S1 1
+#endif
+#ifndef REP_MY
+#define REP_MY 1
+#endif
+#ifndef REP_S2
+#define REP_S2 1
+#endif
+#ifndef REP_MZ
+#define REP_MZ 1
+#endif
+#ifndef REP_S3
+#define REP_S3 1
+#endif
+#ifndef REP_MERGE
+#define REP_MERGE 1
+#endif
+#ifndef REP_M7
+#define REP_M7 1
+#endif
+#ifndef REP_UP
+#define REP_UP 1
+#endif
+#ifndef REP_M8
+#define REP_M8 1
+#endif
+#ifndef REP_DN
+#define REP_DN 1
+#endif
 struct Params { const float* in[27]; float* out; unsigned char* ws; };
 
 #define GRID_BAR() do { XcdBarrier bar_; bar_.bar = (unsigned*)(kws() + WS_CTL) + CW_BAR; bar_.x = xb_xcc_id(); bar_.st = (volatile LAS unsigned*)(lds + MISC_OFF) + 8; xcd_barrier(bar_); } while (0)
@@ -732,7 +784,7 @@
     }
 
 #if PH_P0
-    {
+    _Pragma("unroll 1") for (int rep_ = 0; rep_ < REP_P0; ++rep_) {
         const int tid = ltid(), lane = tid & 63, wave = tid >> 6, G = lgrid(), bid = lbid();
         gu8* ws = kws(); gf32* X = kout(); gbf16* XB = (gbf16*)(ws + WS_XB); gf32* SS = (gf32*)(ws + WS_SS); gf32* ROPE = (gf32*)(ws + WS_ROPE);
         const gf32* xp = kin(0); const gf32* xs = kin(1);
@@ -758,7 +810,7 @@
 #pragma unroll 1
     for (int layer = 0; layer < DEPTH; ++layer) {
 #if PH_WCONV
-        {
+        _Pragma("unroll 1") for (int rep_ = 0; rep_ < REP_WCONV; ++rep_) {
             const int tid = ltid(), lane = tid & 63, wave = tid >> 6, G = lgrid(), bid = lbid();
             LAS float* scr = (LAS float*)(lds + wave * 16384);
             gu8* ws = kws();
@@ -791,88 +843,65 @@
                 for (int ch = 0; ch < NCHUNK; ++ch) {
                     const int row0 = ch * MC; const int L = (row0 < M_PROMPT) ? 2048 : 4096; const int nseq = MC / L;
 #if PH_M1
-                    {
+                    _Pragma("unroll 1") for (int rep_ = 0; rep_ < REP_M1; ++rep_) {
                         gu8* ws = kws();
-                        pg8::Gemm g{(const gbf16*)(ws + WS_XB) + (size_t)row0 * DM, (const gbf16*)(ws + WS_WIN), MC, NIN_PAD, DM, DM, DM, 0, 0}; pg8::StaticOrder S; S.init(MC, NIN_PAD, lgrid(), lbid());
+                        pg8::Gemm g{(const gbf16*)(ws + WS_XB) + (size_t)row0 * DM, (const gbf16*)(ws + WS_WIN), MC, 1024, DM, DM, DM, 0, 0}; pg8::StaticOrder S; S.init(MC, 1024, lgrid(), lbid(), 24);
                         epi::EpiProj E{row0, L - 1};
                         pg8::gemm_phase<epi::EpiProj, true>(lds, g, S, E);
                     }
 #endif
                     GRID_BAR();
-                    {
 #if PH_M2A
-                        {
-                            const int tid = ltid(), G = lgrid(), bid = lbid();
-                            gu8* ws = kws(); const gbf16* PROJ = (const gbf16*)(ws + WS_PROJ); gbf16* XC = (gbf16*)(ws + WS_XC);
-                            const gf32* cw = kin(12) + layer * 4 * 512; const gf32* cb = kin(13) + layer * 512;
-                            for (int idx = bid * NTHREADS + tid; idx < MC * 64; idx += G * NTHREADS) { const int row = idx >> 6, c8 = (idx & 63) * 8, pos = row & (L - 1);
-                                float a[8];
-                                { const f32x4 b0 = *(const gf32x4*)(cb + c8), b1 = *(const gf32x4*)(cb + c8 + 4); a[0] = b0.x; a[1] = b0.y; a[2] = b0.z; a[3] = b0.w; a[4] = b1.x; a[5] = b1.y; a[6] = b1.z; a[7] = b1.w; }
-#pragma unroll
-                                for (int tap = 0; tap < 4; ++tap) { const int p2 = pos + tap - 2; if (p2 >= 0 && p2 < L) {
-                                    const u32x4 xw = *(const gu32x4*)(PROJ + (size_t)(row + tap - 2) * NPROJ + PC_XR + c8); float xv[8]; unpack8(xw, xv);
-                                    const f32x4 w0 = *(const gf32x4*)(cw + tap * 512 + c8), w1 = *(const gf32x4*)(cw + tap * 512 + c8 + 4);
-                                    a[0] += xv[0] * w0.x; a[1] += xv[1] * w0.y; a[2] += xv[2] * w0.z; a[3] += xv[3] * w0.w; a[4] += xv[4] * w1.x; a[5] += xv[5] * w1.y; a[6] += xv[6] * w1.z; a[7] += xv[7] * w1.w; } }
-                                *(gu32x4*)(XC + (size_t)row * 512 + c8) = pack8(a); }
-                        }
-#endif
-#if PH_M2B
-                        {
-                            gu8* ws = kws();
-                            pg8::Gemm g{(const gbf16*)(ws + WS_PROJ) + PC_CQ, (const gbf16*)(ws + WS_WUQ), MC, 768, 384, NPROJ, 384, 0, 0}; pg8::StaticOrder S; S.init(MC, 768, lgrid(), lbid());
-                            epi::EpiMlaQ E{L - 1};
-                            pg8::gemm_phase<epi::EpiMlaQ, true>(lds, g, S, E);
-                        }
-#endif
-#if PH_M2C
-                        {
-                            gu8* ws = kws();
-                            pg8::Gemm g{(const gbf16*)(ws + WS_PROJ) + PC_CKV, (const gbf16*)(ws + WS_WUKV), MC, 1024, 256, NPROJ, 256, 0, 0}; pg8::StaticOrder S; S.init(MC, 1024, lgrid(), (lbid() + 160) % lgrid());
-                            epi::EpiMlaKV E{};
-                            pg8::gemm_phase<epi::EpiMlaKV, true>(lds, g, S, E);
-                        }
-#endif
-                    }
+                    _Pragma("unroll 1") for (int rep_ = 0; rep_ < REP_M2A; ++rep_) {
+                        const int tid = ltid(), G = lgrid(), bid = lbid();
+                        gu8* ws = kws(); const gbf16* PROJ = (const gbf16*)(ws + WS_PROJ); gbf16* XC = (gbf16*)(ws + WS_XC);
+                        const gf32* cw = kin(12) + layer * 4 * 512; const gf32* cb = kin(13) + layer * 512;
+                        for (int idx = bid * NTHREADS + tid; idx < MC * 64; idx += G * NTHREADS) { const int row = idx >> 6, c8 = (idx & 63) * 8, pos = row & (L - 1);
+                            float a[8];
+                            { const f32x4 b0 = *(const gf32x4*)(cb + c8), b1 = *(const gf32x4*)(cb + c8 + 4); a[0] = b0.x; a[1] = b0.y; a[2] = b0.z; a[3] = b0.w; a[4] = b1.x; a[5] = b1.y; a[6] = b1.z; a[7] = b1.w; }
+#pragma unroll
+                            for (int tap = 0; tap < 4; ++tap) { const int p2 = pos + tap - 2; if (p2 >= 0 && p2 < L) {
+                                const u32x4 xw = *(const gu32x4*)(PROJ + (size_t)(row + tap - 2) * NPROJ + PC_XR + c8); float xv[8]; unpack8(xw, xv);
+                                const f32x4 w0 = *(const gf32x4*)(cw + tap * 512 + c8), w1 = *(const gf32x4*)(cw + tap * 512 + c8 + 4);
+                                a[0] += xv[0] * w0.x; a[1] += xv[1] * w0.y; a[2] += xv[2] * w0.z; a[3] += xv[3] * w0.w; a[4] += xv[4] * w1.x; a[5] += xv[5] * w1.y; a[6] += xv[6] * w1.z; a[7] += xv[7] * w1.w; } }
+                            *(gu32x4*)(XC + (size_t)row * 512 + c8) = pack8(a); }
+                    }
+#endif
+#if PH_M1
+                    _Pragma("unroll 1") for (int rep_ = 0; rep_ < REP_M1; ++rep_) {
+                        gu8* ws = kws();
+                        pg8::Gemm g{(const gbf16*)(ws + WS_XB) + (size_t)row0 * DM, (const gbf16*)(ws + WS_WIN), MC, NIN_PAD - 1024, DM, DM, DM, 0, 0}; pg8::StaticOrder S; S.init(MC, NIN_PAD - 1024, lgrid(), lbid(), 0, 24, 4);
+                        epi::EpiProj E{row0, L - 1};
+                        pg8::gemm_phase<epi::EpiProj, true>(lds, g, S, E);
+                    }
+#endif
                     GRID_BAR();
 #if PH_M3
-                    {
+                    _Pragma("unroll 1") for (int rep_ = 0; rep_ < REP_M3; ++rep_) {
                         gu8* ws = kws();
                         pg8::Gemm g{(const gbf16*)(ws + WS_XC), (const gbf16*)(ws + WS_WLRU), MC, 2048, 256, 512, 256, 2, 256}; pg8::StaticOrder S; S.init(MC, 2048, lgrid(), lbid());
                         epi::EpiLru E{layer};
                         pg8::gemm_phase<epi::EpiLru, true>(lds, g, S, E);
                     }
 #endif
-                    GRID_BAR();
-#if PH_MX
-                    {
-                        const int G = lgrid(), bid = lbid();
-                        gu8* ws = kws(); const gbf16* PROJ = (const gbf16*)(ws + WS_PROJ); const gbf16* KVB = (const gbf16*)(ws + WS_KVB); const gbf16* QB = (const gbf16*)(ws + WS_QB); gbf16* Y = (gbf16*)(ws + WS_Y);
-                        const int nqb = L / 256, nunits = nseq * 8 * nqb;
-#pragma unroll 1
-                        for (int ui = bid; ui < nunits; ui += G) { const int qb = ui % nqb, hd = (ui / nqb) & 7, sq = ui / (nqb * 8);
-                            const size_t srow = (size_t)sq * L, qrow = srow + (size_t)qb * 256;
-                            att::mla_unit(lds, KVB + srow * 1024 + hd * 64, PROJ + srow * NPROJ + PC_KR, KVB + srow * 1024 + 512 + hd * 64, L,
-                                          QB + qrow * 768 + hd * 64, QB + qrow * 768 + 512 + hd * 32, Y + qrow * DM + 512 + hd * 64);
-                            __syncthreads(); }
-                    }
-#endif
-#if PH_S1
-                    {
-                        const int tid = ltid(), G = lgrid(), bid = lbid();
-                        gu8* ws = kws(); const gf32x2* AU2 = (const gf32x2*)(ws + WS_AU); gf32x2* SUMF = (gf32x2*)(ws + WS_SUMF); gf32x2* SUMB = (gf32x2*)(ws + WS_SUMB);
-                        for (int idx = bid * NTHREADS + tid; idx < (MC / 32) * 512; idx += G * NTHREADS) { const int c = idx & 511, blk = idx >> 9;
-                            const gf32x2* au = AU2 + (size_t)blk * 32 * 1024 + c;
-                            float Pf = 1.f, Hf = 0.f, Pb = 1.f, Hb = 0.f;
-#pragma unroll 8
-                            for (int t = 0; t < 32; ++t) { const f32x2 v = au[(size_t)t * 1024]; Hf = v.x * Hf + v.y; Pf *= v.x; }
-#pragma unroll 8
-                            for (int t = 31; t >= 0; --t) { const f32x2 v = au[(size_t)t * 1024 + 512]; Hb = v.x * Hb + v.y; Pb *= v.x; }
-                            SUMF[idx] = (f32x2){Pf, Hf}; SUMB[idx] = (f32x2){Pb, Hb}; }
-                    }
-#endif
-                    GRID_BAR();
+#if PH_M2B
+                    _Pragma("unroll 1") for (int rep_ = 0; rep_ < REP_M2B; ++rep_) {
+                        gu8* ws = kws();
+                        pg8::Gemm g{(const gbf16*)(ws + WS_PROJ) + PC_CQ, (const gbf16*)(ws + WS_WUQ), MC, 768, 384, NPROJ, 384, 0, 0}; pg8::StaticOrder S; S.init(MC, 768, lgrid(), lbid());
+                        epi::EpiMlaQ E{L - 1};
+                        pg8::gemm_phase<epi::EpiMlaQ, true>(lds, g, S, E);
+                    }
+#endif
+#if PH_M2C
+                    _Pragma("unroll 1") for (int rep_ = 0; rep_ < REP_M2C; ++rep_) {
+                        gu8* ws = kws();
+                        pg8::Gemm g{(const gbf16*)(ws + WS_PROJ) + PC_CKV, (const gbf16*)(ws + WS_WUKV), MC, 1024, 256, NPROJ, 256, 0, 0}; pg8::StaticOrder S; S.init(MC, 1024, lgrid(), (lbid() + 192) % lgrid());
+                        epi::EpiMlaKV E{};
+                        pg8::gemm_phase<epi::EpiMlaKV, true>(lds, g, S, E);
+                    }
+#endif
 #if PH_MY
-                    {
+                    _Pragma("unroll 1") for (int rep_ = 0; rep_ < REP_MY; ++rep_) {
                         const int tid = ltid(), wave = __builtin_amdgcn_readfirstlane(tid >> 6), G = lgrid(), bid = lbid();
                         gu8* ws = kws(); const gbf16* PROJ = (const gbf16*)(ws + WS_PROJ); gbf16* OA = (gbf16*)(ws + WS_OA); gf32* LSE = (gf32*)(ws + WS_LSE);
                         int ubase = 0;
@@ -893,26 +922,22 @@
                         }
                     }
 #endif
-#if PH_S2
-                    {
-                        const int tid = ltid(), lane = tid & 63, wave = tid >> 6, G = lgrid(), bid = lbid();
-                        gu8* ws = kws();
-                        const int NC = L / 32, cpl = NC / 64, nitems = nseq * 2 * 512;
-                        for (int it = bid * NWAVES + wave; it < nitems; it += G * NWAVES) { const int c = it & 511, dir = (it >> 9) & 1, sq = it >> 10;
-                            const gf32x2* sum = (const gf32x2*)(ws + (dir ? WS_SUMB : WS_SUMF)) + (size_t)sq * NC * 512 + c; gf32* cin = (gf32*)(ws + (dir ? WS_CINB : WS_CINF)) + (size_t)sq * NC * 512 + c;
-                            const int kA = cpl * lane, tA = dir ? NC - 1 - kA : kA, tB = dir ? tA - 1 : tA + 1;
-                            const f32x2 e0 = sum[(size_t)tA * 512]; f32x2 e1 = (f32x2){1.f, 0.f}; if (cpl == 2) e1 = sum[(size_t)tB * 512];
-                            float Ep = e1.x * e0.x, Eh = e1.x * e0.y + e1.y;
-#pragma unroll
-                            for (int off = 1; off < 64; off <<= 1) { const float pp = __shfl_up(Ep, off), hp = __shfl_up(Eh, off); if (lane >= off) { Eh = Ep * hp + Eh; Ep = Ep * pp; } }
-                            float xh = __shfl_up(Eh, 1); if (lane == 0) xh = 0.f;
-                            cin[(size_t)tA * 512] = xh;
-                            if (cpl == 2) cin[(size_t)tB * 512] = e0.x * xh + e0.y; }
-                    }
-#endif
                     GRID_BAR();
+#if PH_MX
+                    _Pragma("unroll 1") for (int rep_ = 0; rep_ < REP_MX; ++rep_) {
+                        const int G = lgrid(), bid = lbid();
+                        gu8* ws = kws(); const gbf16* PROJ = (const gbf16*)(ws + WS_PROJ); const gbf16* KVB = (const gbf16*)(ws + WS_KVB); const gbf16* QB = (const gbf16*)(ws + WS_QB); gbf16* Y = (gbf16*)(ws + WS_Y);
+                        const int nqb = L / 256, nunits = nseq * 8 * nqb;
+#pragma unroll 1
+                        for (int ui = bid; ui < nunits; ui += G) { const int qb = ui % nqb, hd = (ui / nqb) & 7, sq = ui / (nqb * 8);
+                            const size_t srow = (size_t)sq * L, qrow = srow + (size_t)qb * 256;
+                            att::mla_unit(lds, KVB + srow * 1024 + hd * 64, PROJ + srow * NPROJ + PC_KR, KVB + srow * 1024 + 512 + hd * 64, L,
+                                          QB + qrow * 768 + hd * 64, QB + qrow * 768 + 512 + hd * 32, Y + qrow * DM + 512 + hd * 64);
+                            __syncthreads(); }
+                    }
+#endif
 #if PH_MZ
-                    {
+                    _Pragma("unroll 1") for (int rep_ = 0; rep_ < REP_MZ; ++rep_) {
                         const int tid = ltid(), wave = __builtin_amdgcn_readfirstlane(tid >> 6), G = lgrid(), bid = lbid();
                         gu8* ws = kws(); const gbf16* PROJ = (const gbf16*)(ws + WS_PROJ); gbf16* Y = (gbf16*)(ws + WS_Y);
                         const int nqb = L / 64, nunits = nseq * 2 * nqb;
@@ -926,26 +951,22 @@
                                                         Y + base * DM + 1024 + qh * 64, (size_t)DM, nullptr, 0); }
                     }
 #endif
-#if PH_S3
-                    {
+#if PH_S1
+                    _Pragma("unroll 1") for (int rep_ = 0; rep_ < REP_S1; ++rep_) {
                         const int tid = ltid(), G = lgrid(), bid = lbid();
-                        gu8* ws = kws(); const gbf16* PROJ = (const gbf16*)(ws + WS_PROJ); gbf16* Y = (gbf16*)(ws + WS_Y);
-                        const gf32x2* AU2 = (const gf32x2*)(ws + WS_AU); const gf32* CINF = (const gf32*)(ws + WS_CINF); const gf32* CINB = (const gf32*)(ws + WS_CINB);
+                        gu8* ws = kws(); const gf32x2* AU2 = (const gf32x2*)(ws + WS_AU); gf32x2* SUMF = (gf32x2*)(ws + WS_SUMF); gf32x2* SUMB = (gf32x2*)(ws + WS_SUMB);
                         for (int idx = bid * NTHREADS + tid; idx < (MC / 32) * 512; idx += G * NTHREADS) { const int c = idx & 511, blk = idx >> 9;
                             const gf32x2* au = AU2 + (size_t)blk * 32 * 1024 + c;
-                            float hf[32]; float hcur = CINF[idx];
-#pragma unroll
-                            for (int t = 0; t < 32; ++t) { const f32x2 v = au[(size_t)t * 1024]; hcur = v.x * hcur + v.y; hf[t] = hcur; }
-                            hcur = CINB[idx];
-#pragma unroll
-                            for (int t = 31; t >= 0; --t) { const f32x2 v = au[(size_t)t * 1024 + 512]; hcur = v.x * hcur + v.y;
-                                const size_t row = (size_t)blk * 32 + t; const float gx = bf2f(PROJ[row * NPROJ + PC_GT + c]);
-                                const float ge = 0.5f * gx * (1.f + tanhf(0.7978845608028654f * (gx + 0.044715f * gx * gx * gx)));
-                                Y[row * DM + 1536 + c] = (bf16_t)f2bf((hf[t] + hcur) * ge); } }
+                            float Pf = 1.f, Hf = 0.f, Pb = 1.f, Hb = 0.f;
+#pragma unroll 8
+                            for (int t = 0; t < 32; ++t) { const f32x2 v = au[(size_t)t * 1024]; Hf = v.x * Hf + v.y; Pf *= v.x; }
+#pragma unroll 8
+                            for (int t = 31; t >= 0; --t) { const f32x2 v = au[(size_t)t * 1024 + 512]; Hb = v.x * Hb + v.y; Pb *= v.x; }
+                            SUMF[idx] = (f32x2){Pf, Hf}; SUMB[idx] = (f32x2){Pb, Hb}; }
                     }
 #endif
 #if PH_MERGE
-                    {
+                    _Pragma("unroll 1") for (int rep_ = 0; rep_ < REP_MERGE; ++rep_) {
                         const int tid = ltid(), G = lgrid(), bid = lbid();
                         gu8* ws = kws(); gbf16* Y = (gbf16*)(ws + WS_Y); const gbf16* OA = (const gbf16*)(ws + WS_OA); const gf32* LSE = (const gf32*)(ws + WS_LSE);
                         for (int idx = bid * NTHREADS + tid; idx < MC * 64; idx += G * NTHREADS) { const int row = idx >> 6, hd = (idx >> 3) & 7, c8 = (idx & 63) * 8;
@@ -959,8 +980,33 @@
                     }
 #endif
                     GRID_BAR();
+#if PH_S3
+                    _Pragma("unroll 1") for (int rep_ = 0; rep_ < REP_S3; ++rep_) {
+                        const int tid = ltid(), G = lgrid(), bid = lbid();
+                        gu8* ws = kws(); const gbf16* PROJ = (const gbf16*)(ws + WS_PROJ); gbf16* Y = (gbf16*)(ws + WS_Y);
+                        const gf32x2* AU2 = (const gf32x2*)(ws + WS_AU); const gf32x2* SUMF = (const gf32x2*)(ws + WS_SUMF); const gf32x2* SUMB = (const gf32x2*)(ws + WS_SUMB);
+                        const int NC = L / 32;
+                        for (int idx = bid * NTHREADS + tid; idx < (MC / 32) * 512; idx += G * NTHREADS) { const int c = idx & 511, blk = idx >> 9, tc = blk & (NC - 1), sblk = blk - tc;
+                            float hcur = 0.f;
+#pragma unroll 4
+                            for (int k = 0; k < tc; ++k) { const f32x2 e = SUMF[(size_t)(sblk + k) * 512 + c]; hcur = e.x * hcur + e.y; }
+                            const gf32x2* au = AU2 + (size_t)blk * 32 * 1024 + c;
+                            float hf[32];
+#pragma unroll
+                            for (int t = 0; t < 32; ++t) { const f32x2 v = au[(size_t)t * 1024]; hcur = v.x * hcur + v.y; hf[t] = hcur; }
+                            hcur = 0.f;
+#pragma unroll 4
+                            for (int k = NC - 1; k > tc; --k) { const f32x2 e = SUMB[(size_t)(sblk + k) * 512 + c]; hcur = e.x * hcur + e.y; }
+#pragma unroll
+                            for (int t = 31; t >= 0; --t) { const f32x2 v = au[(size_t)t * 1024 + 512]; hcur = v.x * hcur + v.y;
+                                const size_t row = (size_t)blk * 32 + t; const float gx = bf2f(PROJ[row * NPROJ + PC_GT + c]);
+                                const float ge = 0.5f * gx * (1.f + tanhf(0.7978845608028654f * (gx + 0.044715f * gx * gx * gx)));
+                                Y[row * DM + 1536 + c] = (bf16_t)f2bf((hf[t] + hcur) * ge); } }
+                    }
+#endif
+                    GRID_BAR();
 #if PH_M7
-                    {
+                    _Pragma("unroll 1") for (int rep_ = 0; rep_ < REP_M7; ++rep_) {
                         gu8* ws = kws();
                         pg8::Gemm g{(const gbf16*)(ws + WS_Y), (const gbf16*)(ws + WS_WBR), MC, DM, DM, DM, DM, 0, 0}; pg8::StaticOrder S; S.init(MC, DM, lgrid(), lbid());
                         epi::EpiBranch E{};
@@ -969,10 +1015,10 @@
 #endif
                     GRID_BAR();
 #if PH_M8
-                    {
+                    _Pragma("unroll 1") for (int rep_ = 0; rep_ < REP_M8; ++rep_) {
                         gu8* ws = kws();
                         pg8::Gemm g{(const gbf16*)(ws + WS_MG), (const gbf16*)(ws + WS_WOUT), MC, DM, DM, DM, DM, 0, 0}; pg8::StaticOrder S; S.init(MC, DM, lgrid(), lbid());
-                        epi::EpiResidual E{row0, 1.0f};
+                        epi::EpiResidual E{row0, rep_ == REP_M8 - 1 ? 1.0f : 0.0f};
                         pg8::gemm_phase<epi::EpiResidual, true>(lds, g, S, E);
                     }
 #endif
@@ -980,7 +1026,7 @@
                 }
             }
 #if PH_UP
-            {
+            _Pragma("unroll 1") for (int rep_ = 0; rep_ < REP_UP; ++rep_) {
                 gu8* ws = kws();
                 pg8::Gemm g{(const gbf16*)(ws + WS_XB), (const gbf16*)(ws + WS_WUP) + (size_t)f * 11264 * DM, MTOT, 11264, DM, DM, DM, 0, 0}; pg8::StaticOrder S; S.init(MTOT, 11264, lgrid(), lbid());
                 epi::EpiSwiGLU E{};
@@ -989,10 +1035,10 @@
 #endif
             GRID_BAR();
 #if PH_DN
-            {
+            _Pragma("unroll 1") for (int rep_ = 0; rep_ < REP_DN; ++rep_) {
                 gu8* ws = kws();
                 pg8::Gemm g{(const gbf16*)(ws + WS_BIG), (const gbf16*)(ws + WS_WDN) + (size_t)f * DM * DFF, MTOT, DM, DFF, DFF, DFF, 0, 0}; pg8::StaticOrder S; S.init(MTOT, DM, lgrid(), lbid());
-                epi::EpiResidual E{0, 0.5f};
+                epi::EpiResidual E{0, rep_ == REP_DN - 1 ? 0.5f : 0.0f};
                 pg8::gemm_phase<epi::EpiResidual, true>(lds, g, S, E);
             }
 #endif
```

After: 23.65 ms. -2.8%, faster.
